# Kernel optimization log

Hardware: AMD Instinct MI355X
Metric: run time of the kernel (lower is better)

## Reference

```python
"""One inference step of a hybrid diffusion / flow-matching backbone (DEPTH = 2 layers).
The context is an un-noised prefix of the same trunk: context tokens and latent tokens
use the same weights. Context tokens are modulated by c_ctx and read only context
tokens. Latent tokens are modulated by c and read all context tokens plus latent tokens.

Even layers: one combined input projection feeds two parallel head groups, then one
output projection.
  - Bidirectional Mamba-2 SSD heads: centred depthwise conv on x/B/C, grouped B/C,
    chunked scan, SiLU gate, gated RMSNorm.
  - 2-D neighbourhood attention heads: min(8,ROWS) x 16 clamped grid window, learned
    2-D relative-position bias, plus all context keys in the same softmax.
Odd layers: one combined input projection feeds two parallel groups, then one output
projection.
  - Bidirectional S5 groups: 16 channels -> one 64-dim complex-diagonal state, ZOH,
    associative scan, Re(C x) + D u, then GELU + GLU.
  - FNet groups: real part of the orthonormal 2-D DFT over (positions, group channels).
Every layer is followed by a SwiGLU FFN. adaLN shift/scale/gate come from SiLU(cond)
through a per-layer linear map. One final RMSNorm closes both streams.

Inputs:
  x_prompt    (BATCH, SEQ, D_MODEL)          context tokens of new requests
  x_sample    (DEC_BATCH, DEC_SEQ, D_MODEL)  latent tokens (grid width GRID_W)
  cache_na_k  (DEC_BATCH, N_EVEN, PAST_LEN, NA_HEADS, NA_HEAD_DIM)
  cache_na_v  (DEC_BATCH, N_EVEN, PAST_LEN, NA_HEADS, NA_HEAD_DIM)
  state_ssd   (DEC_BATCH, N_EVEN, 2, SSD_HEADS, SSD_HEAD_DIM, SSD_STATE)
              direction 0 = forward, 1 = backward
  state_s5    (DEC_BATCH, N_ODD, 2, S5_GROUPS, S5_STATE, 2)
              direction axis; last axis = (real, imag)
  c           (DEC_BATCH, D_MODEL)
  c_ctx       (D_MODEL,)
  followed by the weights.
Returns the tuple
  (y_prompt        (BATCH, SEQ, D_MODEL),
   y_sample        (DEC_BATCH, DEC_SEQ, D_MODEL),
   new_cache_na_k  (BATCH, N_EVEN, SEQ, NA_HEADS, NA_HEAD_DIM),
   new_cache_na_v  (BATCH, N_EVEN, SEQ, NA_HEADS, NA_HEAD_DIM),
   new_state_ssd   (BATCH, N_EVEN, 2, SSD_HEADS, SSD_HEAD_DIM, SSD_STATE),
   new_state_s5    (BATCH, N_ODD, 2, S5_GROUPS, S5_STATE, 2)).
"""
import math
import jax
import jax.numpy as jnp
from jax import lax

D_MODEL = 1024
BATCH = 32
SEQ = 256
DEPTH = 2
DEC_BATCH = 8
DEC_SEQ = 2048
PAST_LEN = 256

GRID_W = 64
EPS = 1e-6
N_EVEN = (DEPTH + 1) // 2
N_ODD = DEPTH // 2

SSD_HEADS = 8
SSD_HEAD_DIM = 64
SSD_WIDTH = SSD_HEADS * SSD_HEAD_DIM
SSD_GROUPS = 2
SSD_HPG = SSD_HEADS // SSD_GROUPS
SSD_STATE = 64
SSD_GN = SSD_GROUPS * SSD_STATE
SSD_XBC = SSD_WIDTH + 2 * SSD_GN
SSD_CHUNK = 128
CONV_W = 5

NA_HEADS = 8
NA_HEAD_DIM = 64
NA_WIDTH = NA_HEADS * NA_HEAD_DIM
NA_ROWS = 8
NA_COLS = 16
NA_SCALE = NA_HEAD_DIM ** -0.5
CTX_BLOCK = 128

O_XBC = SSD_WIDTH
O_DT = O_XBC + SSD_XBC
O_Q = O_DT + SSD_HEADS
O_K = O_Q + NA_WIDTH
O_V = O_K + NA_WIDTH
EVEN_IN = O_V + NA_WIDTH
EVEN_MIX = SSD_WIDTH + NA_WIDTH

S5_GROUP_CH = 16
S5_GROUPS = 32
S5_WIDTH = S5_GROUPS * S5_GROUP_CH
S5_STATE = 64

FNET_GROUP_CH = 64
FNET_GROUPS = 8
FNET_WIDTH = FNET_GROUPS * FNET_GROUP_CH
ODD_IN = S5_WIDTH + FNET_WIDTH

FFN_HIDDEN = -(-8 * D_MODEL // (3 * 256)) * 256


def rmsnorm(x, g):
    xf = x.astype(jnp.float32)
    y = xf * lax.rsqrt(jnp.mean(xf * xf, axis=-1, keepdims=True) + EPS)
    return (y * g.astype(jnp.float32)).astype(x.dtype)


def adaln(cond, w, b):
    m = jax.nn.silu(cond) @ w + b
    return jnp.split(m, 6, axis=-1)


def modulate(h, shift, scale):
    return h * (1 + scale[:, None]) + shift[:, None]


def swiglu(h, w1, w3, w2):
    return (jax.nn.silu(h @ w1) * (h @ w3)) @ w2


def dwconv(x, w, bias):
    ch = x.shape[-1]
    y = lax.conv_general_dilated(
        x, w[:, None, :].astype(x.dtype), window_strides=(1,),
        padding=[(CONV_W // 2, CONV_W // 2)],
        dimension_numbers=('NWC', 'WIO', 'NWC'), feature_group_count=ch)
    return y + bias.astype(x.dtype)


def ssd_scan(x, dt, a, bmat, cmat, s0):
    f32 = jnp.float32
    b, L, H, P = x.shape
    N = bmat.shape[-1]
    Q = SSD_CHUNK
    nc = L // Q
    xdt = (x.astype(f32) * dt[..., None]).reshape(b, nc, Q, H, P)
    bc = bmat.astype(f32).reshape(b, nc, Q, H, N)
    cc = cmat.astype(f32).reshape(b, nc, Q, H, N)
    cum = jnp.cumsum((dt * a).reshape(b, nc, Q, H), axis=2)
    causal = jnp.tril(jnp.ones((Q, Q), dtype=bool))[None, None, :, :, None]
    seg = cum[:, :, :, None, :] - cum[:, :, None, :, :]
    decay = jnp.exp(jnp.where(causal, seg, -jnp.inf))
    cb = jnp.einsum('bcihn,bcjhn->bcijh', cc, bc)
    y_diag = jnp.einsum('bcijh,bcjhp->bcihp', cb * decay, xdt)
    to_end = jnp.exp(cum[:, :, -1:, :] - cum)
    chunk_states = jnp.einsum('bcjhn,bcjh,bcjhp->bchpn', bc, to_end, xdt)
    chunk_decay = jnp.exp(cum[:, :, -1, :])

    def step(s, inp):
        cs, cd = inp
        return s * cd[:, :, None, None] + cs, s

    s_final, s_in = lax.scan(
        step, s0.astype(f32),
        (jnp.moveaxis(chunk_states, 1, 0), jnp.moveaxis(chunk_decay, 1, 0)))
    s_in = jnp.moveaxis(s_in, 0, 1)
    y_off = jnp.einsum('bcihn,bchpn,bcih->bcihp', cc, s_in, jnp.exp(cum))
    return (y_diag + y_off).reshape(b, L, H, P), s_final


def ssd_mixer(z, xbc, dt_raw, conv_w, conv_b, a_log, dt_bias, d_skip, norm_g, s0):
    f32 = jnp.float32
    b, L, _ = z.shape
    xbc = jax.nn.silu(dwconv(xbc, conv_w, conv_b))
    xs = xbc[..., :SSD_WIDTH].reshape(b, L, SSD_HEADS, SSD_HEAD_DIM)
    bm = jnp.repeat(
        xbc[..., SSD_WIDTH:SSD_WIDTH + SSD_GN].reshape(b, L, SSD_GROUPS, SSD_STATE),
        SSD_HPG, axis=2)
    cm = jnp.repeat(
        xbc[..., SSD_WIDTH + SSD_GN:].reshape(b, L, SSD_GROUPS, SSD_STATE),
        SSD_HPG, axis=2)
    y = d_skip.astype(f32)[:, None] * xs.astype(f32)
    finals = []
    for d in range(2):
        dt = jax.nn.softplus(dt_raw.astype(f32) + dt_bias[d].astype(f32))
        a = -jnp.exp(a_log[d].astype(f32))
        if d == 0:
            yd, sf = ssd_scan(xs, dt, a, bm, cm, s0[:, 0])
        else:
            yd, sf = ssd_scan(
                jnp.flip(xs, 1), jnp.flip(dt, 1), a,
                jnp.flip(bm, 1), jnp.flip(cm, 1), s0[:, 1])
            yd = jnp.flip(yd, 1)
        y = y + yd
        finals.append(sf)
    y = y.reshape(b, L, SSD_WIDTH) * jax.nn.silu(z.astype(f32))
    y = rmsnorm(y, norm_g)
    return y.astype(z.dtype), jnp.stack(finals, axis=1)


def ctx_attention(q, k, v):
    b, Lc, H, Dh = q.shape
    nb = Lc // CTX_BLOCK
    qb = jnp.moveaxis(q.reshape(b, nb, CTX_BLOCK, H, Dh), 1, 0)

    def blk(qi):
        s = jnp.einsum('bqhd,bkhd->bhqk', qi, k).astype(jnp.float32) * NA_SCALE
        p = jax.nn.softmax(s, axis=-1).astype(v.dtype)
        return jnp.einsum('bhqk,bkhd->bqhd', p, v)

    o = lax.map(blk, qb)
    return jnp.moveaxis(o, 0, 1).reshape(b, Lc, H * Dh)


def latent_na(q, k, v, k_ctx, v_ctx, rpb):
    b, L, H, Dh = q.shape
    rows = L // GRID_W
    kr = min(NA_ROWS, rows)
    qg = q.reshape(b, rows, GRID_W, H, Dh)
    kg = k.reshape(b, rows, GRID_W, H, Dh)
    vg = v.reshape(b, rows, GRID_W, H, Dh)
    col = jnp.arange(GRID_W)
    cs = jnp.clip(col - NA_COLS // 2, 0, GRID_W - NA_COLS)
    col_ok = (col[None, :] >= cs[:, None]) & (col[None, :] < cs[:, None] + NA_COLS)
    dc_idx = jnp.clip(col[None, :] - col[:, None] + NA_COLS - 1, 0, 2 * NA_COLS - 2)
    rpb32 = rpb.astype(jnp.float32)

    def row_block(r):
        rs = jnp.clip(r - kr // 2, 0, rows - kr)
        qr = lax.dynamic_index_in_dim(qg, r, axis=1, keepdims=False)
        kb = lax.dynamic_slice_in_dim(kg, rs, kr, axis=1)
        vb = lax.dynamic_slice_in_dim(vg, rs, kr, axis=1)
        dr_idx = rs + jnp.arange(kr) - r + NA_ROWS - 1
        bias = rpb32[:, dr_idx][:, :, dc_idx]
        s_loc = (jnp.einsum('bqhd,bikhd->bhqik', qr, kb).astype(jnp.float32) * NA_SCALE
                 + jnp.transpose(bias, (0, 2, 1, 3))[None])
        s_loc = jnp.where(col_ok[None, None, :, None, :], s_loc, -jnp.inf)
        s_loc = s_loc.reshape(b, H, GRID_W, kr * GRID_W)
        s_ctx = jnp.einsum('bqhd,bkhd->bhqk', qr, k_ctx).astype(jnp.float32) * NA_SCALE
        p = jax.nn.softmax(jnp.concatenate([s_loc, s_ctx], axis=-1), axis=-1).astype(v.dtype)
        p_loc = p[..., :kr * GRID_W].reshape(b, H, GRID_W, kr, GRID_W)
        return (jnp.einsum('bhqik,bikhd->bqhd', p_loc, vb)
                + jnp.einsum('bhqk,bkhd->bqhd', p[..., kr * GRID_W:], v_ctx))

    o = lax.map(row_block, jnp.arange(rows))
    return jnp.moveaxis(o, 0, 1).reshape(b, L, H * Dh)


def even_project(h, w_in):
    b, L, _ = h.shape
    p = h @ w_in
    heads = lambda t: t.reshape(b, L, NA_HEADS, NA_HEAD_DIM)
    return (p[..., :O_XBC], p[..., O_XBC:O_DT], p[..., O_DT:O_Q],
            heads(p[..., O_Q:O_K]), heads(p[..., O_K:O_V]), heads(p[..., O_V:]))


def even_context(h, w_in, conv_w, conv_b, a_log, dt_bias, d_skip, ssd_g, w_out):
    z, xbc, dt_raw, q, k, v = even_project(h, w_in)
    s0 = jnp.zeros((h.shape[0], 2, SSD_HEADS, SSD_HEAD_DIM, SSD_STATE), jnp.float32)
    y_ssd, st = ssd_mixer(z, xbc, dt_raw, conv_w, conv_b, a_log, dt_bias, d_skip, ssd_g, s0)
    o_na = ctx_attention(q, k, v)
    return jnp.concatenate([y_ssd, o_na.astype(y_ssd.dtype)], axis=-1) @ w_out, k, v, st


def even_latent(h, w_in, conv_w, conv_b, a_log, dt_bias, d_skip, ssd_g, rpb, w_out,
                k_ctx, v_ctx, s0):
    z, xbc, dt_raw, q, k, v = even_project(h, w_in)
    y_ssd, _ = ssd_mixer(z, xbc, dt_raw, conv_w, conv_b, a_log, dt_bias, d_skip, ssd_g, s0)
    o_na = latent_na(q, k, v, k_ctx.astype(k.dtype), v_ctx.astype(v.dtype), rpb)
    return jnp.concatenate([y_ssd, o_na.astype(y_ssd.dtype)], axis=-1) @ w_out


def s5_discretize(lam_re, lam_im, log_step):
    step = jnp.exp(log_step)[:, None]
    mag = jnp.exp(lam_re * step)
    a_re = mag * jnp.cos(lam_im * step)
    a_im = mag * jnp.sin(lam_im * step)
    den = lam_re * lam_re + lam_im * lam_im
    k_re = ((a_re - 1) * lam_re + a_im * lam_im) / den
    k_im = (a_im * lam_re - (a_re - 1) * lam_im) / den
    return a_re, a_im, k_re, k_im


def s5_scan(a_re, a_im, bu_re, bu_im, s0_re, s0_im):
    bu_re = bu_re.at[:, 0].add(a_re * s0_re - a_im * s0_im)
    bu_im = bu_im.at[:, 0].add(a_re * s0_im + a_im * s0_re)
    ar = jnp.broadcast_to(a_re, bu_re.shape)
    ai = jnp.broadcast_to(a_im, bu_im.shape)

    def combine(e1, e2):
        a1r, a1i, b1r, b1i = e1
        a2r, a2i, b2r, b2i = e2
        return (a1r * a2r - a1i * a2i, a1r * a2i + a1i * a2r,
                a2r * b1r - a2i * b1i + b2r, a2r * b1i + a2i * b1r + b2i)

    _, _, xr, xi = lax.associative_scan(combine, (ar, ai, bu_re, bu_im), axis=1)
    return xr, xi


def s5_mixer(u, lam_re, lam_im, log_step, b_re, b_im, c_re, c_im, d_skip, glu_w, glu_b, s0):
    f32 = jnp.float32
    b, L, _ = u.shape
    uf = u.astype(f32)
    ug = uf.reshape(b, L, S5_GROUPS, S5_GROUP_CH)
    br, bi, cr, ci = (t.astype(f32) for t in (b_re, b_im, c_re, c_im))
    s0 = s0.astype(f32)
    y = uf * d_skip.astype(f32)
    finals = []
    for d in range(2):
        a_re, a_im, k_re, k_im = s5_discretize(
            lam_re[d].astype(f32), lam_im[d].astype(f32), log_step[d].astype(f32))
        bb_re = k_re[..., None] * br - k_im[..., None] * bi
        bb_im = k_re[..., None] * bi + k_im[..., None] * br
        ud = ug if d == 0 else jnp.flip(ug, axis=1)
        bu_re = jnp.einsum('blgc,gpc->blgp', ud, bb_re)
        bu_im = jnp.einsum('blgc,gpc->blgp', ud, bb_im)
        xr, xi = s5_scan(a_re, a_im, bu_re, bu_im, s0[:, d, ..., 0], s0[:, d, ..., 1])
        finals.append(jnp.stack([xr[:, -1], xi[:, -1]], axis=-1))
        if d == 1:
            xr, xi = jnp.flip(xr, axis=1), jnp.flip(xi, axis=1)
        y = y + (jnp.einsum('gcp,blgp->blgc', cr, xr)
                 - jnp.einsum('gcp,blgp->blgc', ci, xi)).reshape(b, L, S5_WIDTH)
    g = jax.nn.gelu(y)
    out = g * jax.nn.sigmoid(g @ glu_w.astype(f32) + glu_b.astype(f32))
    return out.astype(u.dtype), jnp.stack(finals, axis=1)


def fnet_mixer(u):
    b, L, _ = u.shape
    ug = u.astype(jnp.float32).reshape(b, L, FNET_GROUPS, FNET_GROUP_CH)
    f = jnp.fft.fftn(ug, axes=(1, 3), norm='ortho').real
    return f.reshape(b, L, FNET_WIDTH).astype(u.dtype)


def odd_mixer(h, w_in, lam_re, lam_im, log_step, b_re, b_im, c_re, c_im, d_skip, glu_w,
              glu_b, w_out, s0):
    p = h @ w_in
    y_s5, st = s5_mixer(p[..., :S5_WIDTH], lam_re, lam_im, log_step, b_re, b_im, c_re,
                        c_im, d_skip, glu_w, glu_b, s0)
    y_f = fnet_mixer(p[..., S5_WIDTH:])
    return jnp.concatenate([y_s5, y_f], axis=-1) @ w_out, st


def setup_inputs(seed: int = 0) -> dict:
    key = jax.random.key(seed)
    ks = iter(jax.random.split(key, 64))
    f32 = jnp.float32
    nrm = lambda shape, s: jax.random.normal(next(ks), shape, f32) * s
    D = D_MODEL
    F = FFN_HIDDEN
    E = N_EVEN
    O = N_ODD
    dt0 = jnp.exp(jax.random.uniform(next(ks), (E, 2, SSD_HEADS), f32,
                                     minval=math.log(1e-3), maxval=math.log(1e-1)))
    dt_bias = dt0 + jnp.log(-jnp.expm1(-dt0))
    a_log = jnp.log(jax.random.uniform(next(ks), (E, 2, SSD_HEADS), f32, minval=1.0, maxval=16.0))
    n = jnp.arange(S5_STATE, dtype=f32)
    lam_re = -0.5 + nrm((O, 2, S5_GROUPS, S5_STATE), 0.01)
    lam_im = math.pi * n + nrm((O, 2, S5_GROUPS, S5_STATE), 0.01)
    log_step = jax.random.uniform(next(ks), (O, 2, S5_GROUPS), f32,
                                  minval=math.log(1e-3), maxval=math.log(1e-1))
    return {
        'x_prompt': nrm((BATCH, SEQ, D), 1.0),
        'x_sample': nrm((DEC_BATCH, DEC_SEQ, D), 1.0),
        'cache_na_k': nrm((DEC_BATCH, E, PAST_LEN, NA_HEADS, NA_HEAD_DIM), 1.0),
        'cache_na_v': nrm((DEC_BATCH, E, PAST_LEN, NA_HEADS, NA_HEAD_DIM), 1.0),
        'state_ssd': nrm((DEC_BATCH, E, 2, SSD_HEADS, SSD_HEAD_DIM, SSD_STATE), 0.5),
        'state_s5': nrm((DEC_BATCH, O, 2, S5_GROUPS, S5_STATE, 2), 0.5),
        'c': nrm((DEC_BATCH, D), 1.0),
        'c_ctx': nrm((D,), 1.0),
        'mod_w': nrm((DEPTH, D, 6 * D), 0.5 * D ** -0.5),
        'mod_b': nrm((DEPTH, 6 * D), 0.02),
        'norm1_g': 1.0 + nrm((DEPTH, D), 0.02),
        'norm2_g': 1.0 + nrm((DEPTH, D), 0.02),
        'ffn_w1': nrm((DEPTH, D, F), D ** -0.5),
        'ffn_w3': nrm((DEPTH, D, F), D ** -0.5),
        'ffn_w2': nrm((DEPTH, F, D), F ** -0.5),
        'final_g': 1.0 + nrm((D,), 0.02),
        'ev_w_in': nrm((E, D, EVEN_IN), D ** -0.5),
        'ev_conv_w': nrm((E, CONV_W, SSD_XBC), CONV_W ** -0.5),
        'ev_conv_b': nrm((E, SSD_XBC), 0.02),
        'ev_a_log': a_log,
        'ev_dt_bias': dt_bias,
        'ev_d_skip': 1.0 + nrm((E, SSD_HEADS), 0.1),
        'ev_ssd_norm_g': 1.0 + nrm((E, SSD_WIDTH), 0.02),
        'ev_rpb': nrm((E, NA_HEADS, 2 * NA_ROWS - 1, 2 * NA_COLS - 1), 0.1),
        'ev_w_out': nrm((E, EVEN_MIX, D), EVEN_MIX ** -0.5),
        'od_w_in': nrm((O, D, ODD_IN), D ** -0.5),
        'od_lam_re': lam_re,
        'od_lam_im': lam_im,
        'od_log_step': log_step,
        'od_b_re': nrm((O, S5_GROUPS, S5_STATE, S5_GROUP_CH), (2 * S5_GROUP_CH) ** -0.5),
        'od_b_im': nrm((O, S5_GROUPS, S5_STATE, S5_GROUP_CH), (2 * S5_GROUP_CH) ** -0.5),
        'od_c_re': nrm((O, S5_GROUPS, S5_GROUP_CH, S5_STATE), S5_STATE ** -0.5),
        'od_c_im': nrm((O, S5_GROUPS, S5_GROUP_CH, S5_STATE), S5_STATE ** -0.5),
        'od_d_skip': nrm((O, S5_WIDTH), 0.5),
        'od_glu_w': nrm((O, S5_WIDTH, S5_WIDTH), S5_WIDTH ** -0.5),
        'od_glu_b': nrm((O, S5_WIDTH), 0.02),
        'od_w_out': nrm((O, ODD_IN, D), ODD_IN ** -0.5),
    }


def reference(x_prompt, x_sample, cache_na_k, cache_na_v, state_ssd, state_s5, c, c_ctx,
              mod_w, mod_b, norm1_g, norm2_g, ffn_w1, ffn_w3, ffn_w2, final_g,
              ev_w_in, ev_conv_w, ev_conv_b, ev_a_log, ev_dt_bias, ev_d_skip, ev_ssd_norm_g,
              ev_rpb, ev_w_out, od_w_in, od_lam_re, od_lam_im, od_log_step, od_b_re, od_b_im,
              od_c_re, od_c_im, od_d_skip, od_glu_w, od_glu_b, od_w_out):
    xc = x_prompt
    xl = x_sample
    new_k, new_v, new_ssd, new_s5 = [], [], [], []
    for i in range(DEPTH):
        j = i // 2
        mc = adaln(c_ctx[None], mod_w[i], mod_b[i])
        ml = adaln(c, mod_w[i], mod_b[i])
        hc = modulate(rmsnorm(xc, norm1_g[i]), mc[0], mc[1])
        hl = modulate(rmsnorm(xl, norm1_g[i]), ml[0], ml[1])
        if i % 2 == 0:
            oc, kc, vc, sc = even_context(
                hc, ev_w_in[j], ev_conv_w[j], ev_conv_b[j], ev_a_log[j], ev_dt_bias[j],
                ev_d_skip[j], ev_ssd_norm_g[j], ev_w_out[j])
            ol = even_latent(
                hl, ev_w_in[j], ev_conv_w[j], ev_conv_b[j], ev_a_log[j], ev_dt_bias[j],
                ev_d_skip[j], ev_ssd_norm_g[j], ev_rpb[j], ev_w_out[j],
                cache_na_k[:, j], cache_na_v[:, j], state_ssd[:, j])
            new_k.append(kc)
            new_v.append(vc)
            new_ssd.append(sc)
        else:
            zero = jnp.zeros((xc.shape[0], 2, S5_GROUPS, S5_STATE, 2), jnp.float32)
            oc, sc = odd_mixer(
                hc, od_w_in[j], od_lam_re[j], od_lam_im[j], od_log_step[j], od_b_re[j],
                od_b_im[j], od_c_re[j], od_c_im[j], od_d_skip[j], od_glu_w[j], od_glu_b[j],
                od_w_out[j], zero)
            ol, _ = odd_mixer(
                hl, od_w_in[j], od_lam_re[j], od_lam_im[j], od_log_step[j], od_b_re[j],
                od_b_im[j], od_c_re[j], od_c_im[j], od_d_skip[j], od_glu_w[j], od_glu_b[j],
                od_w_out[j], state_s5[:, j])
            new_s5.append(sc)
        xc = xc + mc[2][:, None] * oc.astype(xc.dtype)
        xl = xl + ml[2][:, None] * ol.astype(xl.dtype)
        hc = modulate(rmsnorm(xc, norm2_g[i]), mc[3], mc[4])
        hl = modulate(rmsnorm(xl, norm2_g[i]), ml[3], ml[4])
        xc = xc + mc[5][:, None] * swiglu(hc, ffn_w1[i], ffn_w3[i], ffn_w2[i])
        xl = xl + ml[5][:, None] * swiglu(hl, ffn_w1[i], ffn_w3[i], ffn_w2[i])
    y_prompt = rmsnorm(xc, final_g)
    y_sample = rmsnorm(xl, final_g)
    new_cache_na_k = jnp.stack(new_k, axis=1)
    new_cache_na_v = jnp.stack(new_v, axis=1)
    new_state_ssd = jnp.stack(new_ssd, axis=1)
    new_state_s5 = jnp.stack(new_s5, axis=1)
    return (y_prompt, y_sample, new_cache_na_k, new_cache_na_v, new_state_ssd, new_state_s5)
```

## Files before the change

### kernel.hip

```cpp
#include <hip/hip_runtime.h>
#include <hip/hip_cooperative_groups.h>
#include <cstdio>
#include <cstdint>
namespace cg = cooperative_groups;

#ifndef MK_MODE
#define MK_MODE 0
#endif

#define LAS __attribute__((address_space(3)))
typedef unsigned short bf16;
typedef short bf16x8 __attribute__((ext_vector_type(8)));
typedef float f32x4 __attribute__((ext_vector_type(4)));
typedef unsigned u32x4 __attribute__((ext_vector_type(4)));
typedef unsigned u32x2 __attribute__((ext_vector_type(2)));

constexpr int D = 1024, TC = 8192, TL = 16384, T = 24576, FF = 2816;
constexpr int PLD = 2816;
constexpr int PZ = 0, PQ = 512, PX = 1024, PK = 1792, PV = 2304;
constexpr int NPH = 20;
constexpr int LDS_BYTES = 147456;
constexpr int SLOT_OFF = LDS_BYTES - 64;
constexpr size_t MiB = 1u << 20;
constexpr size_t WS_CTL = 0, CTL_BYTES = 524288, WS_BAR = 4096;
constexpr size_t WS_MODV = 64 * 1024;
constexpr size_t WS_DT = 1 * MiB;
constexpr size_t WS_WEVIN = 2 * MiB;
constexpr size_t WS_WEVOUT = 8 * MiB;
constexpr size_t WS_WODIN = 10 * MiB;
constexpr size_t WS_WODOUT = 13 * MiB;
constexpr size_t WS_WGLU = 15 * MiB;
constexpr size_t WS_DFTC = 15 * MiB + 512 * 1024;
constexpr size_t WS_WFUP = 16 * MiB;
constexpr size_t WS_WFDN = 27 * MiB;
constexpr size_t WS_WBS = 33 * MiB;
constexpr size_t WS_WWY = 37 * MiB;
constexpr size_t WS_DFTL = 45 * MiB;
constexpr size_t WS_R1 = 62 * MiB;
constexpr size_t WS_R2 = 110 * MiB;
constexpr size_t WS_END = 242 * MiB;
constexpr size_t R2_A2 = 0, R2_ZTL = 48 * MiB, R2_ZTC = 80 * MiB, R2_G5 = 96 * MiB;
constexpr size_t O_K = 25165824, O_V = 29360128, O_SSD = 33554432, O_S5 = 35651584;

struct Args { const float* in[37]; float* out; unsigned char* ws; int ph_lo, ph_hi; };

__device__ __forceinline__ unsigned f2bf(float f) { unsigned u = __builtin_bit_cast(unsigned, f); return (u + 0x7fffu + ((u >> 16) & 1u)) >> 16; }
__device__ __forceinline__ unsigned pk2(float lo, float hi) { return f2bf(lo) | (f2bf(hi) << 16); }
__device__ __forceinline__ float bflo(unsigned u) { return __builtin_bit_cast(float, u << 16); }
__device__ __forceinline__ float bfhi(unsigned u) { return __builtin_bit_cast(float, u & 0xffff0000u); }
__device__ __forceinline__ unsigned cvt_pk_bf16(float lo, float hi) { unsigned r; asm volatile("v_cvt_pk_bf16_f32 %0, %1, %2" : "=v"(r) : "v"(lo), "v"(hi)); return r; }
__device__ __forceinline__ u32x4 pack8(f32x4 a, f32x4 b) { u32x4 w; w.x = cvt_pk_bf16(a[0], a[1]); w.y = cvt_pk_bf16(a[2], a[3]); w.z = cvt_pk_bf16(b[0], b[1]); w.w = cvt_pk_bf16(b[2], b[3]); return w; }
__device__ __forceinline__ float silu_f(float x) { return x / (1.f + __expf(-x)); }
__device__ __forceinline__ float sigmoid_f(float x) { return 1.f / (1.f + __expf(-x)); }
__device__ __forceinline__ float gelu_tanh(float x) { const float u = 0.7978845608028654f * (x + 0.044715f * x * x * x); const float t = 1.f - 2.f / (__expf(2.f * u) + 1.f); return 0.5f * x * (1.f + t); }
__device__ __forceinline__ float wave_sum(float v) {
#pragma unroll
    for (int o = 1; o < 64; o <<= 1) v += __shfl_xor(v, o);
    return v;
}
__device__ __forceinline__ int mod_row(int row) { return row < TC ? 0 : 1 + ((row - TC) >> 11); }
#define LDS_WAIT() asm volatile("s_waitcnt lgkmcnt(0)" ::: "memory")
__device__ __forceinline__ int opaque_tid() { int t = threadIdx.x; asm volatile("" : "+v"(t)); return t; }
__device__ __forceinline__ f32x4 mma16(bf16x8 a, bf16x8 b, f32x4 c) { return __builtin_amdgcn_mfma_f32_16x16x32_bf16(a, b, c, 0, 0, 0); }
__device__ __forceinline__ bf16x8 ldfrag(const bf16* base, int stride, int lane, int ks) { return *(const bf16x8*)(base + (lane & 15) * stride + ks * 32 + (lane >> 4) * 8); }

namespace pg8 {
constexpr int BM = 256, BK = 64, HALF = 128, HTB = HALF * BK * 2, NXCD = 8, WGM = 8;
__host__ __device__ __forceinline__ int lds_byte(int r, int c) { const int st = (r >> 4) * 2 + (c >> 5), rr = r & 15, cc = c & 31, ob = rr * 64 + cc * 2; return st * 1024 + (ob ^ (((ob >> 9) & 1) << 5)); }
__host__ __device__ __forceinline__ void stage_rc(int b, int& R, int& C) { const int st = b / 1024, sb = b % 1024, swz = sb ^ (((sb >> 9) & 1) << 5); R = (st >> 1) * 16 + swz / 64; C = (st & 1) * 32 + (swz % 64) / 2; }
__host__ __device__ __forceinline__ int perm32(int rho) { const int n = rho >> 4, i = rho & 15; return 8 * (i >> 2) + 4 * n + (i & 3); }
struct Unit { int pm, pn; };
struct Gemm { const bf16* A; const bf16* Bt; int K, lda, ldb; };
struct StaticOrder {
    int nM, nN, nwg, G, c;
    __device__ void init(int M, int N, int G_, int c_) { nM = M / BM; nN = N / BM; nwg = nM * nN; G = G_; c = c_; }
    __device__ bool next(int i, Unit& u) const {
        const long L = (long)i * G + c; if (L >= nwg) return false;
        int wgid = (int)L; { const int q = nwg / NXCD, r = nwg % NXCD, xcd = wgid % NXCD, off = wgid / NXCD; wgid = (xcd < r ? xcd * (q + 1) : r * (q + 1) + (xcd - r) * q) + off; }
        const int nig = WGM * nN, gid = wgid / nig, fm = gid * WGM, gsz = (nM - fm) < WGM ? (nM - fm) : WGM;
        u.pm = fm + ((wgid % nig) % gsz); u.pn = (wgid % nig) / gsz; return true;
    }
};
struct SchedS5 {
    int G, c, nunits;
    __device__ bool next(int i, Unit& u) const { const long L = (long)i * G + c; if (L >= nunits) return false; u.pm = (int)L; u.pn = (int)L / 6; return true; }
};
template <class F> struct Epi8 {
    static constexpr bool PERM = true;
    F f;
    __device__ __forceinline__ void operator()(const f32x4 (&acc)[2][2][4][2], const Unit& u, int wr, int wc, int fr, int fq) const {
#pragma unroll
        for (int ai = 0; ai < 2; ++ai)
#pragma unroll
            for (int m = 0; m < 4; ++m) { const int row = u.pm * BM + ai * HALF + wr * 64 + m * 16 + fr;
#pragma unroll
                for (int bj = 0; bj < 2; ++bj) { const int col0 = u.pn * BM + bj * HALF + wc * 32 + 8 * fq; f(row, col0, acc[ai][bj][m][0], acc[ai][bj][m][1]); } }
    }
};

template <class Epi, class Sched>
__device__ __forceinline__ void gemm_phase(LAS unsigned char* lds, const Gemm g, const Sched& S, const Epi& E) {
    const int tid = opaque_tid(), wid = __builtin_amdgcn_readfirstlane(tid >> 6), lane = tid & 63, wr = wid >> 2, wc = wid & 3, fr = lane & 15, fq = lane >> 4;
    const int K = g.K, nt = K / BK;
    unsigned voffA[2], voffB[2];
#pragma unroll
    for (int i = 0; i < 2; ++i) { int R, C; stage_rc(tid * 16 + i * 8192, R, C); const int Rb = (R & ~31) + perm32(R & 31);
        voffA[i] = (unsigned)(R * g.lda + C) * 2u; voffB[i] = (unsigned)(Rb * g.ldb + C) * 2u; }
    const size_t kstep = (size_t)(BK * 2);
    const size_t hstepA = (size_t)HALF * g.lda * 2, hstepB = (size_t)HALF * g.ldb * 2;
    const size_t tstepA = 2 * hstepA, tstepB = 2 * hstepB;
    const unsigned ldsw = (unsigned)wid * 1024u;
    const int aoff = lds_byte(wr * 64 + fr, fq * 8), boff = lds_byte(wc * 32 + fr, fq * 8);
#define PG8_SA(b, h) (((b) * 2 + (h)) * HTB)
#define PG8_SB(b, h) ((4 + (b) * 2 + (h)) * HTB)
#define PG8_STAGE(bufoff, gbase, voff) do { _Pragma("unroll") for (int _i = 0; _i < 2; ++_i) \
        __builtin_amdgcn_global_load_lds((const unsigned*)((const char*)(gbase) + (voff)[_i]), (LAS unsigned*)(lds + (bufoff) + ldsw + _i * 8192), 16, 0, 0); } while (0)
#define PG8_LDA(dst, b, h) do { _Pragma("unroll") for (int m = 0; m < 4; ++m) _Pragma("unroll") for (int k = 0; k < 2; ++k) dst[m][k] = *(const LAS bf16x8*)(lds + PG8_SA(b, h) + aoff + m * 2048 + k * 1024); } while (0)
#define PG8_LDB(dst, b, h) do { _Pragma("unroll") for (int n = 0; n < 2; ++n) _Pragma("unroll") for (int k = 0; k < 2; ++k) dst[n][k] = *(const LAS bf16x8*)(lds + PG8_SB(b, h) + boff + n * 2048 + k * 1024); } while (0)
#define PG8_MMA(ai, bj, At, Bt) do { __builtin_amdgcn_s_setprio(1); _Pragma("unroll") for (int m = 0; m < 4; ++m) _Pragma("unroll") for (int n = 0; n < 2; ++n) _Pragma("unroll") for (int k = 0; k < 2; ++k) \
        acc[ai][bj][m][n] = __builtin_amdgcn_mfma_f32_16x16x32_bf16(Bt[n][k], At[m][k], acc[ai][bj][m][n], 0, 0, 0); __builtin_amdgcn_s_setprio(0); } while (0)
#define PG8_WAIT_V(n) asm volatile("s_waitcnt vmcnt(" #n ")" ::: "memory")
#define PG8_WAIT_L(n) asm volatile("s_waitcnt lgkmcnt(" #n ")" ::: "memory")
#define PG8_BAR __builtin_amdgcn_s_barrier()
#define PG8_SCHED __builtin_amdgcn_sched_barrier(0)
    Unit cur, nxt; int ui = 0;
    if (!S.next(0, cur)) return;
    f32x4 acc[2][2][4][2];
#pragma unroll
    for (int a = 0; a < 2; ++a)
#pragma unroll
        for (int b = 0; b < 2; ++b)
#pragma unroll
            for (int m = 0; m < 4; ++m)
#pragma unroll
                for (int n = 0; n < 2; ++n) acc[a][b][m][n] = (f32x4){0.f, 0.f, 0.f, 0.f};
    bf16x8 At[4][2], B0[2][2], B1[2][2];
    const char* cA = (const char*)g.A + (size_t)cur.pm * tstepA; const char* cB = (const char*)g.Bt + (size_t)cur.pn * tstepB;
    PG8_STAGE(PG8_SB(0, 0), cB, voffB); PG8_STAGE(PG8_SB(0, 1), cB + hstepB, voffB); PG8_STAGE(PG8_SA(0, 0), cA, voffA); PG8_STAGE(PG8_SA(0, 1), cA + hstepA, voffA);
    if (wr == 1) PG8_BAR;
    PG8_WAIT_V(2); PG8_BAR;
    PG8_STAGE(PG8_SB(1, 0), cB + kstep, voffB); PG8_STAGE(PG8_SA(1, 0), cA + kstep, voffA); PG8_STAGE(PG8_SB(1, 1), cB + hstepB + kstep, voffB);
    PG8_WAIT_V(6); PG8_BAR;
    for (;;) {
        const bool has_next = S.next(ui + 1, nxt);
        const char* nA = has_next ? (const char*)g.A + (size_t)nxt.pm * tstepA : cA; const char* nB = has_next ? (const char*)g.Bt + (size_t)nxt.pn * tstepB : cB;
        for (int t = 0; t < nt; t += 2) {
            const bool last = (t == nt - 2);
            const char* a1 = cA + (size_t)(t + 1) * kstep;
            const char* a2 = last ? nA : cA + (size_t)(t + 2) * kstep; const char* b2 = last ? nB : cB + (size_t)(t + 2) * kstep;
            const char* a3 = a2 + kstep; const char* b3 = b2 + kstep;
            PG8_LDB(B0, 0, 0); PG8_LDB(B1, 0, 1); PG8_SCHED; PG8_LDA(At, 0, 0); PG8_STAGE(PG8_SA(1, 1), a1 + hstepA, voffA);
            PG8_WAIT_V(8); PG8_WAIT_L(0); PG8_BAR; PG8_MMA(0, 0, At, B0); PG8_MMA(0, 1, At, B1); PG8_BAR; PG8_SCHED;
            PG8_LDA(At, 0, 1); PG8_STAGE(PG8_SB(0, 0), b2, voffB); PG8_STAGE(PG8_SB(0, 1), b2 + hstepB, voffB); PG8_STAGE(PG8_SA(0, 0), a2, voffA);
            PG8_WAIT_V(8); PG8_WAIT_L(0); PG8_BAR; PG8_MMA(1, 0, At, B0); PG8_MMA(1, 1, At, B1); PG8_BAR; PG8_SCHED;
            PG8_LDB(B0, 1, 0); PG8_LDB(B1, 1, 1); PG8_SCHED; PG8_LDA(At, 1, 0); PG8_STAGE(PG8_SA(0, 1), a2 + hstepA, voffA);
            PG8_WAIT_V(8); PG8_WAIT_L(0); PG8_BAR; PG8_MMA(0, 0, At, B0); PG8_MMA(0, 1, At, B1); PG8_BAR; PG8_SCHED;
            PG8_LDA(At, 1, 1); PG8_STAGE(PG8_SB(1, 0), b3, voffB); PG8_STAGE(PG8_SB(1, 1), b3 + hstepB, voffB); PG8_STAGE(PG8_SA(1, 0), a3, voffA);
            PG8_WAIT_V(8); PG8_WAIT_L(0); PG8_BAR; PG8_MMA(1, 0, At, B0); PG8_MMA(1, 1, At, B1); PG8_BAR; PG8_SCHED;
        }
        if (wr == 0) PG8_BAR;
        { const int t2 = opaque_tid(); const int w2 = __builtin_amdgcn_readfirstlane(t2 >> 6); E(acc, cur, w2 >> 2, w2 & 3, t2 & 15, (t2 & 63) >> 4); }
        if (!has_next) break;
#pragma unroll
        for (int a = 0; a < 2; ++a)
#pragma unroll
            for (int b = 0; b < 2; ++b)
#pragma unroll
                for (int m = 0; m < 4; ++m)
#pragma unroll
                    for (int n = 0; n < 2; ++n) acc[a][b][m][n] = (f32x4){0.f, 0.f, 0.f, 0.f};
        cur = nxt; cA = nA; cB = nB; ++ui;
        if (wr == 1) PG8_BAR;
    }
    PG8_WAIT_V(0);
    PG8_BAR;
#undef PG8_SA
#undef PG8_SB
#undef PG8_STAGE
#undef PG8_LDA
#undef PG8_LDB
#undef PG8_MMA
#undef PG8_WAIT_V
#undef PG8_WAIT_L
#undef PG8_BAR
#undef PG8_SCHED
}
}

struct EInProj0 { bf16* PROJ; float* DT; float* outk; float* outv;
    __device__ __forceinline__ void operator()(int row, int col, f32x4 v0, f32x4 v1) const {
        if (col < 2816) {
            if (col >= PQ && col < PX) { v0 = v0 * 0.125f; v1 = v1 * 0.125f; }
            *(u32x4*)(PROJ + (size_t)row * PLD + col) = pack8(v0, v1);
            if (row < TC && col >= PK) { float* o = (col < PV) ? outk + (size_t)row * 512 + (col - PK) : outv + (size_t)row * 512 + (col - PV); *(f32x4*)o = v0; *(f32x4*)(o + 4) = v1; }
        } else if (col == 2816) { float* o = DT + (size_t)row * 8; *(f32x4*)o = v0; *(f32x4*)(o + 4) = v1; }
    } };
struct EResid { const float* xp; const float* xs; float* XR; const float* gate; int first;
    __device__ __forceinline__ void operator()(int row, int col, f32x4 v0, f32x4 v1) const {
        const float* g = gate + mod_row(row) * 6144 + col;
        const float* b = first ? (row < TC ? xp + (size_t)row * D : xs + (size_t)(row - TC) * D) + col : XR + (size_t)row * D + col;
        const f32x4 g0 = *(const f32x4*)g, g1 = *(const f32x4*)(g + 4), b0 = *(const f32x4*)b, b1 = *(const f32x4*)(b + 4);
        float* o = XR + (size_t)row * D + col; *(f32x4*)o = b0 + g0 * v0; *(f32x4*)(o + 4) = b1 + g1 * v1;
    } };
struct ESwiglu { bf16* G;
    __device__ __forceinline__ void operator()(int row, int col, f32x4 v0, f32x4 v1) const {
        u32x2 w; w.x = cvt_pk_bf16(silu_f(v0[0]) * v1[0], silu_f(v0[1]) * v1[1]); w.y = cvt_pk_bf16(silu_f(v0[2]) * v1[2], silu_f(v0[3]) * v1[3]);
        *(u32x2*)(G + (size_t)row * FF + (col >> 1)) = w;
    } };
struct EInProj1 { bf16* A2; bf16* ZTL; bf16* ZTC;
    __device__ __forceinline__ void operator()(int row, int col, f32x4 v0, f32x4 v1) const {
        if (col < 512) { const int g = col >> 4, cc = col & 15, ch = row >> 4, j = row & 15;
            *(u32x4*)(A2 + ((size_t)(g * 1536 + ch)) * 512 + j * 16 + cc) = pack8(v0, v1);
        } else { const int cs = (col - 512) >> 9, n = (col - 512) & 511; bf16* p; size_t st;
            if (row < TC) { const int b = row >> 8, l = row & 255; p = ZTC + ((size_t)(b * 512 + n)) * 512 + cs * 256 + l; st = 512; }
            else { const int r2 = row - TC, b = r2 >> 11, l = r2 & 2047; p = ZTL + ((size_t)(b * 512 + n)) * 4096 + cs * 2048 + l; st = 4096; }
#pragma unroll
            for (int e = 0; e < 4; ++e) { p[(size_t)e * st] = (bf16)f2bf(v0[e]); p[(size_t)(e + 4) * st] = (bf16)f2bf(v1[e]); }
        }
    } };
struct ESloc { float* S;
    __device__ __forceinline__ void operator()(int row, int col, f32x4 v0, f32x4 v1) const { float* o = S + (size_t)row * 256 + (col & 255); *(f32x4*)o = v0; *(f32x4*)(o + 4) = v1; } };
struct EY { bf16* G5;
    __device__ __forceinline__ void operator()(int row, int col, f32x4 v0, f32x4 v1) const {
        const int g = row / 1536, ch = row - g * 1536, c2 = col & 255, i = c2 >> 4, cc = c2 & 15;
        f32x4 a, b;
#pragma unroll
        for (int e = 0; e < 4; ++e) { a[e] = gelu_tanh(v0[e]); b[e] = gelu_tanh(v1[e]); }
        *(u32x4*)(G5 + (size_t)(ch * 16 + i) * 512 + g * 16 + cc) = pack8(a, b);
    } };
struct EGlu { const bf16* G5; const float* bias; bf16* MIX2;
    __device__ __forceinline__ void operator()(int row, int col, f32x4 v0, f32x4 v1) const {
        const u32x4 gr = *(const u32x4*)(G5 + (size_t)row * 512 + col); const f32x4 b0 = *(const f32x4*)(bias + col), b1 = *(const f32x4*)(bias + col + 4);
        f32x4 a, b;
        a[0] = bflo(gr.x) * sigmoid_f(v0[0] + b0[0]); a[1] = bfhi(gr.x) * sigmoid_f(v0[1] + b0[1]); a[2] = bflo(gr.y) * sigmoid_f(v0[2] + b0[2]); a[3] = bfhi(gr.y) * sigmoid_f(v0[3] + b0[3]);
        b[0] = bflo(gr.z) * sigmoid_f(v1[0] + b1[0]); b[1] = bfhi(gr.z) * sigmoid_f(v1[1] + b1[1]); b[2] = bflo(gr.w) * sigmoid_f(v1[2] + b1[2]); b[3] = bfhi(gr.w) * sigmoid_f(v1[3] + b1[3]);
        *(u32x4*)(MIX2 + (size_t)row * D + col) = pack8(a, b);
    } };
struct EFnetL { bf16* MIX2;
    __device__ __forceinline__ void operator()(int row, int col, f32x4 v0, f32x4 v1) const { const int b = col >> 9, n = col & 511; *(u32x4*)(MIX2 + (size_t)(TC + b * 2048 + row) * D + 512 + n) = pack8(v0, v1); } };
struct EFnetC { bf16* MIX2;
    __device__ __forceinline__ void operator()(int row, int col, f32x4 v0, f32x4 v1) const { const int b = col >> 9, n = col & 511; *(u32x4*)(MIX2 + (size_t)(b * 256 + row) * D + 512 + n) = pack8(v0, v1); } };

__device__ __forceinline__ int evin_dst(int n) {
    if (n < 512) return n;
    if (n < 1280) return n - 512 + PX;
    if (n < 1288) return n - 1280 + 2816;
    if (n < 1800) return n - 1288 + PQ;
    if (n < 2312) return n - 1800 + PK;
    return n - 2312 + PV;
}
template <int MODE> __device__ __forceinline__ int dst_row(int n) {
    if (MODE == 0) return n;
    if (MODE == 1) return evin_dst(n);
    if (MODE == 2) return 8 * (n >> 2) + (n & 3);
    return 8 * (n >> 2) + 4 + (n & 3);
}
template <int MODE> __device__ __forceinline__ void transpose_item(const float* W, int K, int N, int ldw, bf16* WT, float* scr, int item, int lane) {
    const int nblk = (N + 127) >> 7, kb = item / nblk, nb = item - kb * nblk, k0 = 32 * kb, n0 = 128 * nb;
    const int nn = n0 + 4 * (lane & 31); const bool ok = nn < N;
    f32x4 v[16];
#pragma unroll
    for (int i = 0; i < 16; ++i) { const int kk = 2 * i + (lane >> 5); v[i] = ok ? *(const f32x4*)(W + (size_t)(k0 + kk) * ldw + nn) : (f32x4){0.f, 0.f, 0.f, 0.f}; }
#pragma unroll
    for (int i = 0; i < 16; ++i) { const int kk = 2 * i + (lane >> 5); float* s = scr + kk * 129 + 4 * (lane & 31); s[0] = v[i][0]; s[1] = v[i][1]; s[2] = v[i][2]; s[3] = v[i][3]; }
    LDS_WAIT(); asm volatile("" ::: "memory");
#pragma unroll
    for (int j = 0; j < 2; ++j) { const int n = lane + 64 * j;
        if (n0 + n < N) { const float* s = scr + n; bf16* o = WT + (size_t)dst_row<MODE>(n0 + n) * K + k0;
#pragma unroll
            for (int q = 0; q < 4; ++q) { u32x4 w; w.x = pk2(s[(8 * q) * 129], s[(8 * q + 1) * 129]); w.y = pk2(s[(8 * q + 2) * 129], s[(8 * q + 3) * 129]); w.z = pk2(s[(8 * q + 4) * 129], s[(8 * q + 5) * 129]); w.w = pk2(s[(8 * q + 6) * 129], s[(8 * q + 7) * 129]);
                *(u32x4*)(o + 8 * q) = w; } } }
    LDS_WAIT(); asm volatile("" ::: "memory");
}
template <int MODE> __device__ __forceinline__ void transpose_all(const float* W, int K, int N, int ldw, bf16* WT, float* scr, int gw, int NGW, int lane) {
    const int nitems = (K >> 5) * ((N + 127) >> 7);
    for (int it = gw; it < nitems; it += NGW) transpose_item<MODE>(W, K, N, ldw, WT, scr, it, lane);
}
__device__ __forceinline__ void fold_item(const float* W, bf16* WT, float* scr, int item, int lane) {
    const int g = item >> 6, k0 = (item & 63) * 16;
    for (int i = 0; i < 16; ++i) scr[i * 65 + lane] = W[(size_t)(k0 + i) * 1024 + 512 + g * 64 + lane];
    scr[16 * 65 + lane] = cospif(lane * (1.f / 32.f)) * 0.125f; scr[16 * 65 + 64 + lane] = sinpif(lane * (1.f / 32.f)) * 0.125f;
    LDS_WAIT(); asm volatile("" ::: "memory");
    float ac[16], as[16];
#pragma unroll
    for (int kk = 0; kk < 16; ++kk) { ac[kk] = 0.f; as[kk] = 0.f; }
    for (int c = 0; c < 64; ++c) { const int idx = (c * lane) & 63; const float ct = scr[16 * 65 + idx], st = scr[16 * 65 + 64 + idx];
#pragma unroll
        for (int kk = 0; kk < 16; ++kk) { const float w = scr[kk * 65 + c]; ac[kk] += w * ct; as[kk] += w * st; } }
    bf16* oc = WT + (size_t)(512 + g * 64 + lane) * 1024 + k0; bf16* os = WT + (size_t)(1024 + g * 64 + lane) * 1024 + k0;
#pragma unroll
    for (int q = 0; q < 2; ++q) {
        u32x4 a, b; a.x = pk2(ac[8 * q], ac[8 * q + 1]); a.y = pk2(ac[8 * q + 2], ac[8 * q + 3]); a.z = pk2(ac[8 * q + 4], ac[8 * q + 5]); a.w = pk2(ac[8 * q + 6], ac[8 * q + 7]);
        b.x = pk2(as[8 * q], as[8 * q + 1]); b.y = pk2(as[8 * q + 2], as[8 * q + 3]); b.z = pk2(as[8 * q + 4], as[8 * q + 5]); b.w = pk2(as[8 * q + 6], as[8 * q + 7]);
        *(u32x4*)(oc + 8 * q) = a; *(u32x4*)(os + 8 * q) = b; }
    LDS_WAIT(); asm volatile("" ::: "memory");
}
__device__ __forceinline__ void cpow(float lre, float lim, float step, float e, float& re, float& im) {
    const float mag = __expf(e * lre * step); float tr = e * (lim * step * 0.15915494309189535f); tr -= floorf(tr);
    re = mag * cospif(2.f * tr); im = mag * sinpif(2.f * tr);
}
__device__ __forceinline__ void s5_k(float lre, float lim, float step, float& kr, float& ki) {
    const float zr = lre * step, zi = lim * step;
    if (zr * zr + zi * zi < 0.01f) {
        float pr = 1.f, pi = 0.f, sr = 1.f, si = 0.f; const float inv[4] = {0.5f, 1.f / 6.f, 1.f / 24.f, 1.f / 120.f};
#pragma unroll
        for (int q = 0; q < 4; ++q) { const float nr = pr * zr - pi * zi, ni = pr * zi + pi * zr; pr = nr; pi = ni; sr += pr * inv[q]; si += pi * inv[q]; }
        kr = step * sr; ki = step * si;
    } else { float ar, ai; cpow(lre, lim, step, 1.f, ar, ai); ar -= 1.f; const float den = lre * lre + lim * lim; kr = (ar * lre + ai * lim) / den; ki = (ai * lre - ar * lim) / den; }
}

__device__ __forceinline__ void prologue(const Args& A, unsigned char* lds) {
    const int tid = opaque_tid(), lane = tid & 63, wave = tid >> 6, G = gridDim.x;
    const int gw = blockIdx.x * 8 + wave, NGW = G * 8;
    const int gt = blockIdx.x * 512 + tid, NGT = G * 512;
    unsigned char* ws = A.ws;
    float* scr = (float*)(lds + wave * 17408);
    for (int item = blockIdx.x; item < 384; item += G) {
        const int layer = item / 192, rem = item - layer * 192, n0 = (rem >> 2) * 128, kq = rem & 3;
        float* sc = (float*)lds;
        float* red = (float*)(lds + 9216);
        __syncthreads();
        for (int i = tid; i < 9 * 256; i += 512) { const int r = i >> 8, k = kq * 256 + (i & 255); const float v = r == 0 ? A.in[7][k] : A.in[6][(r - 1) * 1024 + k]; sc[i] = silu_f(v); }
        const float* W = A.in[8] + ((size_t)layer * 1024 + kq * 256 + wave * 32) * 6144 + n0 + 2 * lane;
        float wx[32], wy[32];
#pragma unroll
        for (int u = 0; u < 32; ++u) { const float* p = W + (size_t)u * 6144; wx[u] = p[0]; wy[u] = p[1]; }
        __syncthreads();
        float ax[9], ay[9];
#pragma unroll
        for (int r = 0; r < 9; ++r) { ax[r] = 0.f; ay[r] = 0.f; }
#pragma unroll
        for (int u = 0; u < 32; ++u)
#pragma unroll
            for (int r = 0; r < 9; ++r) { const float s = sc[r * 256 + wave * 32 + u]; ax[r] += s * wx[u]; ay[r] += s * wy[u]; }
#pragma unroll
        for (int r = 0; r < 9; ++r) { red[(wave * 9 + r) * 128 + 2 * lane] = ax[r]; red[(wave * 9 + r) * 128 + 2 * lane + 1] = ay[r]; }
        __syncthreads();
        for (int i = tid; i < 9 * 128; i += 512) { const int r = i >> 7, l = i & 127; float s = kq == 0 ? A.in[9][layer * 6144 + n0 + l] : 0.f;
#pragma unroll
            for (int w = 0; w < 8; ++w) s += red[(w * 9 + r) * 128 + l];
            atomicAdd(((float*)(ws + WS_MODV)) + (layer * 9 + r) * 6144 + n0 + l, s); }
    }
    __syncthreads();
    transpose_all<1>(A.in[16], 1024, 2824, 2824, (bf16*)(ws + WS_WEVIN), scr, gw, NGW, lane);
    transpose_all<0>(A.in[24], 1024, 1024, 1024, (bf16*)(ws + WS_WEVOUT), scr, gw, NGW, lane);
    transpose_all<0>(A.in[25], 1024, 512, 1024, (bf16*)(ws + WS_WODIN), scr, gw, NGW, lane);
    transpose_all<0>(A.in[36], 1024, 1024, 1024, (bf16*)(ws + WS_WODOUT), scr, gw, NGW, lane);
    transpose_all<0>(A.in[34], 512, 512, 512, (bf16*)(ws + WS_WGLU), scr, gw, NGW, lane);
    transpose_all<2>(A.in[12], 1024, 2816, 2816, (bf16*)(ws + WS_WFUP), scr, gw, NGW, lane);
    transpose_all<3>(A.in[13], 1024, 2816, 2816, (bf16*)(ws + WS_WFUP), scr, gw, NGW, lane);
    transpose_all<0>(A.in[14], 2816, 1024, 1024, (bf16*)(ws + WS_WFDN), scr, gw, NGW, lane);
    for (int it = gw; it < 512; it += NGW) fold_item(A.in[25], (bf16*)(ws + WS_WODIN), scr, it, lane);
    { u32x4* z = (u32x4*)(ws + WS_WEVIN + (size_t)2824 * 1024 * 2); const int n16 = 248 * 1024 * 2 / 16; for (int i = gt; i < n16; i += NGT) z[i] = (u32x4){0u, 0u, 0u, 0u}; }
    { bf16* DL = (bf16*)(ws + WS_DFTL); const float sc = 0.02209708691207961f;
      for (int i = gt; i < 2048 * 256; i += NGT) { const int k = i >> 8, l0 = (i & 255) * 8; float c[8], s[8];
#pragma unroll
        for (int e = 0; e < 8; ++e) { const int m = (k * (l0 + e)) & 2047; const float x = m * (1.f / 1024.f); c[e] = cospif(x) * sc; s[e] = -sinpif(x) * sc; }
        u32x4 a, b; a.x = pk2(c[0], c[1]); a.y = pk2(c[2], c[3]); a.z = pk2(c[4], c[5]); a.w = pk2(c[6], c[7]); b.x = pk2(s[0], s[1]); b.y = pk2(s[2], s[3]); b.z = pk2(s[4], s[5]); b.w = pk2(s[6], s[7]);
        *(u32x4*)(DL + (size_t)k * 4096 + l0) = a; *(u32x4*)(DL + (size_t)k * 4096 + 2048 + l0) = b; }
      bf16* DC = (bf16*)(ws + WS_DFTC); const float sc2 = 0.0625f;
      for (int i = gt; i < 256 * 32; i += NGT) { const int k = i >> 5, l0 = (i & 31) * 8; float c[8], s[8];
#pragma unroll
        for (int e = 0; e < 8; ++e) { const int m = (k * (l0 + e)) & 255; const float x = m * (1.f / 128.f); c[e] = cospif(x) * sc2; s[e] = -sinpif(x) * sc2; }
        u32x4 a, b; a.x = pk2(c[0], c[1]); a.y = pk2(c[2], c[3]); a.z = pk2(c[4], c[5]); a.w = pk2(c[6], c[7]); b.x = pk2(s[0], s[1]); b.y = pk2(s[2], s[3]); b.z = pk2(s[4], s[5]); b.w = pk2(s[6], s[7]);
        *(u32x4*)(DC + (size_t)k * 512 + l0) = a; *(u32x4*)(DC + (size_t)k * 512 + 256 + l0) = b; } }
    { const float* lamr = A.in[26]; const float* lami = A.in[27]; const float* lstep = A.in[28];
      const float* bre = A.in[29]; const float* bim = A.in[30]; const float* cre = A.in[31]; const float* cim = A.in[32]; const float* dsk = A.in[33];
      bf16* WY = (bf16*)(ws + WS_WWY); bf16* BS = (bf16*)(ws + WS_WBS);
      { float* Qr = (float*)lds; float* Qi = Qr + 2048; float* Tt = Qi + 2048;
        for (int item = blockIdx.x; item < 512; item += G) {
          const int g = item >> 4, tau = item & 15;
          __syncthreads();
#pragma unroll
          for (int q = 0; q < 4; ++q) { const int e = tid + 512 * q, d = e >> 10, p = (e >> 4) & 63, cp = e & 15;
              const float step = __expf(lstep[d * 32 + g]); const float lre = lamr[(d * 32 + g) * 64 + p], lim = lami[(d * 32 + g) * 64 + p];
              float kr, ki; s5_k(lre, lim, step, kr, ki); float pr, pi; cpow(lre, lim, step, (float)tau, pr, pi);
              const float br = bre[(g * 64 + p) * 16 + cp], bi = bim[(g * 64 + p) * 16 + cp];
              const float tbr = kr * br - ki * bi, tbi = kr * bi + ki * br;
              Qr[e] = pr * tbr - pi * tbi; Qi[e] = pr * tbi + pi * tbr; }
          __syncthreads();
          { const int d = tid >> 8, c = (tid >> 4) & 15, cp = tid & 15; float acc = 0.f;
            for (int p = 0; p < 64; ++p) acc += cre[(g * 16 + c) * 64 + p] * Qr[(d * 64 + p) * 16 + cp] - cim[(g * 16 + c) * 64 + p] * Qi[(d * 64 + p) * 16 + cp];
            Tt[tid] = acc; }
          __syncthreads();
          if (tid < 256) { const int c = tid >> 4, cp = tid & 15; const float t0 = Tt[tid], t1 = Tt[256 + tid];
              bf16* base = WY + (size_t)g * 256 * 512;
              if (tau == 0) { const float v = t0 + t1 + (c == cp ? dsk[g * 16 + c] : 0.f); for (int ii = 0; ii < 16; ++ii) base[(size_t)(ii * 16 + c) * 512 + ii * 16 + cp] = (bf16)f2bf(v); }
              else { for (int ii = tau; ii < 16; ++ii) base[(size_t)(ii * 16 + c) * 512 + (ii - tau) * 16 + cp] = (bf16)f2bf(t0);
                     for (int ii = 0; ii < 16 - tau; ++ii) base[(size_t)(ii * 16 + c) * 512 + (ii + tau) * 16 + cp] = (bf16)f2bf(t1); } }
        }
        __syncthreads(); }
      for (int i = gt; i < 32 * 16 * 16 * 128; i += NGT) {
          const int p = i & 63, d = (i >> 6) & 1, c = (i >> 7) & 15, ii = (i >> 11) & 15, g = i >> 15;
          const float step = __expf(lstep[d * 32 + g]); const float lre = lamr[(d * 32 + g) * 64 + p], lim = lami[(d * 32 + g) * 64 + p];
          float pr, pi; cpow(lre, lim, step, d == 0 ? (float)(ii + 1) : (float)(16 - ii), pr, pi);
          const float cr = cre[(g * 16 + c) * 64 + p], ci = cim[(g * 16 + c) * 64 + p];
          const float vr = cr * pr - ci * pi, vi = cr * pi + ci * pr;
          bf16* rowp = WY + ((size_t)g * 256 + ii * 16 + c) * 512 + 256 + d * 128;
          rowp[p] = (bf16)f2bf(vr); rowp[64 + p] = (bf16)f2bf(-vi);
      }
      for (int i = gt; i < 32 * 2 * 64 * 256; i += NGT) {
          const int cp = i & 15, j = (i >> 4) & 15, p = (i >> 8) & 63, d = (i >> 14) & 1, g = i >> 15;
          const float step = __expf(lstep[d * 32 + g]); const float lre = lamr[(d * 32 + g) * 64 + p], lim = lami[(d * 32 + g) * 64 + p];
          float kr, ki; s5_k(lre, lim, step, kr, ki); float pr, pi; cpow(lre, lim, step, d == 0 ? (float)(15 - j) : (float)j, pr, pi);
          const float br = bre[(g * 64 + p) * 16 + cp], bi = bim[(g * 64 + p) * 16 + cp];
          const float tbr = kr * br - ki * bi, tbi = kr * bi + ki * br;
          bf16* o = BS + ((size_t)g * 256 + d * 128 + p) * 256 + j * 16 + cp;
          o[0] = (bf16)f2bf(pr * tbr - pi * tbi); o[(size_t)64 * 256] = (bf16)f2bf(pr * tbi + pi * tbr);
      }
    }
}

__device__ __forceinline__ void norm_phase(const float* xp, const float* xs, const float* XR, int first, const float* gam, const float* shift, const float* scale, bf16* H) {
    const int tid_ = opaque_tid(); const int lane = tid_ & 63, gw = blockIdx.x * 8 + (tid_ >> 6), NGW = gridDim.x * 8;
    for (int row = gw; row < T; row += NGW) {
        const float* xr = first ? (row < TC ? xp + (size_t)row * D : xs + (size_t)(row - TC) * D) : XR + (size_t)row * D;
        f32x4 v[4]; float s = 0.f;
#pragma unroll
        for (int j = 0; j < 4; ++j) { v[j] = *(const f32x4*)(xr + 4 * lane + 256 * j); s += (v[j][0] * v[j][0] + v[j][1] * v[j][1]) + (v[j][2] * v[j][2] + v[j][3] * v[j][3]); }
        const float rstd = rsqrtf(wave_sum(s) * (1.f / D) + 1e-6f);
        const int mr = mod_row(row);
#pragma unroll
        for (int j = 0; j < 4; ++j) { const int c = 4 * lane + 256 * j; const f32x4 g = *(const f32x4*)(gam + c), sh = *(const f32x4*)(shift + mr * 6144 + c), sc = *(const f32x4*)(scale + mr * 6144 + c);
            const f32x4 y = v[j] * rstd * g * (sc + 1.f) + sh; u32x2 w; w.x = cvt_pk_bf16(y[0], y[1]); w.y = cvt_pk_bf16(y[2], y[3]); *(u32x2*)(H + (size_t)row * D + c) = w; }
    }
}
__device__ __forceinline__ void final_norm_phase(float* XR, const float* gam) {
    const int tid_ = opaque_tid(); const int lane = tid_ & 63, gw = blockIdx.x * 8 + (tid_ >> 6), NGW = gridDim.x * 8;
    for (int row = gw; row < T; row += NGW) {
        float* xr = XR + (size_t)row * D; f32x4 v[4]; float s = 0.f;
#pragma unroll
        for (int j = 0; j < 4; ++j) { v[j] = *(const f32x4*)(xr + 4 * lane + 256 * j); s += (v[j][0] * v[j][0] + v[j][1] * v[j][1]) + (v[j][2] * v[j][2] + v[j][3] * v[j][3]); }
        const float rstd = rsqrtf(wave_sum(s) * (1.f / D) + 1e-6f);
#pragma unroll
        for (int j = 0; j < 4; ++j) { const int c = 4 * lane + 256 * j; const f32x4 g = *(const f32x4*)(gam + c); *(f32x4*)(xr + c) = v[j] * rstd * g; }
    }
}
__device__ __forceinline__ void gate_phase(const bf16* YD, bf16* PROJ, const float* gam) {
    const int tid_ = opaque_tid(); const int lane = tid_ & 63, gw = blockIdx.x * 8 + (tid_ >> 6), NGW = gridDim.x * 8;
    for (int row = gw; row < T; row += NGW) {
        const u32x4 a = *(const u32x4*)(YD + (size_t)row * 512 + 8 * lane), b = *(const u32x4*)(YD + ((size_t)T + row) * 512 + 8 * lane), z = *(const u32x4*)(PROJ + (size_t)row * PLD + 8 * lane);
        float y[8];
        y[0] = (bflo(a.x) + bflo(b.x)) * silu_f(bflo(z.x)); y[1] = (bfhi(a.x) + bfhi(b.x)) * silu_f(bfhi(z.x));
        y[2] = (bflo(a.y) + bflo(b.y)) * silu_f(bflo(z.y)); y[3] = (bfhi(a.y) + bfhi(b.y)) * silu_f(bfhi(z.y));
        y[4] = (bflo(a.z) + bflo(b.z)) * silu_f(bflo(z.z)); y[5] = (bfhi(a.z) + bfhi(b.z)) * silu_f(bfhi(z.z));
        y[6] = (bflo(a.w) + bflo(b.w)) * silu_f(bflo(z.w)); y[7] = (bfhi(a.w) + bfhi(b.w)) * silu_f(bfhi(z.w));
        float s = 0.f;
#pragma unroll
        for (int e = 0; e < 8; ++e) s += y[e] * y[e];
        const float rstd = rsqrtf(wave_sum(s) * (1.f / 512.f) + 1e-6f);
        const f32x4 g0 = *(const f32x4*)(gam + 8 * lane), g1 = *(const f32x4*)(gam + 8 * lane + 4);
        u32x4 o; o.x = cvt_pk_bf16(y[0] * rstd * g0[0], y[1] * rstd * g0[1]); o.y = cvt_pk_bf16(y[2] * rstd * g0[2], y[3] * rstd * g0[3]);
        o.z = cvt_pk_bf16(y[4] * rstd * g1[0], y[5] * rstd * g1[1]); o.w = cvt_pk_bf16(y[6] * rstd * g1[2], y[7] * rstd * g1[3]);
        *(u32x4*)(PROJ + (size_t)row * PLD + 8 * lane) = o;
    }
}

__device__ __forceinline__ void ssd_item(const Args& A, unsigned char* lds, int item) {
    const int tid = opaque_tid(), lane = tid & 63, w = __builtin_amdgcn_readfirstlane(tid >> 6), fr = lane & 15, fq = lane >> 4;
    int seq, dir, h, L, tok0, nch; bool lat;
    if (item < 128) { lat = true; seq = item >> 4; dir = (item >> 3) & 1; h = item & 7; L = 2048; tok0 = TC + seq * 2048; nch = 16; }
    else { const int it = item - 128; lat = false; seq = it >> 4; dir = (it >> 3) & 1; h = it & 7; L = 256; tok0 = seq * 256; nch = 2; }
    const int g = h >> 2;
    bf16* Cm = (bf16*)lds; bf16* Bm = Cm + 128 * 72; bf16* XT = Bm + 128 * 72; bf16* BT = XT + 64 * 136; bf16* Mm = BT + 64 * 136; bf16* ST = Mm + 128 * 136;
    float* cum = (float*)(ST + 64 * 72); float* dtv = cum + 128; float* da = dtv + 128;
    const bf16* PROJ = (const bf16*)(A.ws + WS_R2); const float* DT = (const float*)(A.ws + WS_DT); bf16* YD = (bf16*)(A.ws + WS_R1);
    const float* convw = A.in[17]; const float* convb = A.in[18];
    const int pt = w >> 1, nt0 = 2 * (w & 1);
    f32x4 st[2];
#pragma unroll
    for (int q = 0; q < 2; ++q)
#pragma unroll
        for (int r = 0; r < 4; ++r) { const int p = 16 * pt + 4 * fq + r, n = 16 * (nt0 + q) + fr; st[q][r] = lat ? A.in[4][(size_t)((seq * 2 + dir) * 8 + h) * 4096 + p * 64 + n] : 0.f; }
    const float Aneg = -__expf(A.in[19][dir * 8 + h]); const float dtb = A.in[20][dir * 8 + h]; const float Dh = A.in[21][h];
    float* cwl = da + 128;
    for (int i = tid; i < 6 * 192; i += 512) { const int wv = i / 192, cc = i - wv * 192; const int ch = cc < 64 ? h * 64 + cc : (cc < 128 ? 512 + g * 64 + (cc - 64) : 640 + g * 64 + (cc - 128));
        cwl[i] = wv < 5 ? convw[wv * 768 + ch] : convb[ch]; }
    for (int c = 0; c < nch; ++c) {
        int tl = tid; asm volatile("" : "+v"(tl));
        float dav = 0.f;
        if (tid < 128) { const int j = tid; const int t = dir ? (L - 1 - (c * 128 + j)) : (c * 128 + j); const float x = DT[(size_t)(tok0 + t) * 8 + h] + dtb; const float dt = x > 20.f ? x : log1pf(__expf(x)); dtv[j] = dt; dav = dt * Aneg;
#pragma unroll
            for (int o = 1; o < 64; o <<= 1) { const float tv = __shfl_up(dav, o); if (lane >= o) dav += tv; }
            if (tid == 63) da[0] = dav; }
#pragma unroll
        for (int q = 0; q < 2; ++q)
#pragma unroll
            for (int r = 0; r < 4; ++r) ST[(16 * pt + 4 * fq + r) * 72 + 16 * (nt0 + q) + fr] = (bf16)f2bf(st[q][r]);
        u32x4 raw[2][5];
#define SSD_ISSUE(B0) do { _Pragma("unroll") for (int it = 0; it < 2; ++it) { const int idx = tl + 512 * (it + (B0)); const int j = idx / 24, cgp = idx - j * 24; const int t = dir ? (L - 1 - (c * 128 + j)) : (c * 128 + j); \
            const int ch = cgp < 8 ? h * 64 + cgp * 8 : (cgp < 16 ? 512 + g * 64 + (cgp - 8) * 8 : 640 + g * 64 + (cgp - 16) * 8); \
            _Pragma("unroll") for (int wv = 0; wv < 5; ++wv) { const int tt = min(max(t + wv - 2, 0), L - 1); raw[it][wv] = *(const u32x4*)(PROJ + (size_t)(tok0 + tt) * PLD + PX + ch); } } } while (0)
        SSD_ISSUE(0);
        __syncthreads();
        if (tid < 128) { if (tid >= 64) dav += da[0]; cum[tid] = dav; }
        __syncthreads();
        const float cl = cum[127];
        for (int bt = 0; bt < 3; ++bt) {
#pragma unroll
        for (int it = 0; it < 2; ++it) { const int idx = tl + 512 * (it + 2 * bt); const int j = idx / 24, cgp = idx - j * 24; const int t = dir ? (L - 1 - (c * 128 + j)) : (c * 128 + j);
            const int cc0 = cgp * 8;
            float acc[8];
            { const f32x4 b0 = *(const f32x4*)(cwl + 5 * 192 + cc0), b1 = *(const f32x4*)(cwl + 5 * 192 + cc0 + 4); acc[0] = b0[0]; acc[1] = b0[1]; acc[2] = b0[2]; acc[3] = b0[3]; acc[4] = b1[0]; acc[5] = b1[1]; acc[6] = b1[2]; acc[7] = b1[3]; }
#pragma unroll
            for (int wv = 0; wv < 5; ++wv) { const int tt = t + wv - 2; const float mk = (tt >= 0 && tt < L) ? 1.f : 0.f; const u32x4 rw = raw[it][wv];
                const f32x4 w0 = *(const f32x4*)(cwl + wv * 192 + cc0) * mk, w1 = *(const f32x4*)(cwl + wv * 192 + cc0 + 4) * mk;
                acc[0] += w0[0] * bflo(rw.x); acc[1] += w0[1] * bfhi(rw.x); acc[2] += w0[2] * bflo(rw.y); acc[3] += w0[3] * bfhi(rw.y);
                acc[4] += w1[0] * bflo(rw.z); acc[5] += w1[1] * bfhi(rw.z); acc[6] += w1[2] * bflo(rw.w); acc[7] += w1[3] * bfhi(rw.w); }
#pragma unroll
            for (int e = 0; e < 8; ++e) acc[e] = silu_f(acc[e]);
            if (cgp < 8) { const float dt = dtv[j];
#pragma unroll
                for (int e = 0; e < 8; ++e) XT[(cgp * 8 + e) * 136 + j] = (bf16)f2bf(acc[e] * dt); }
            else if (cgp < 16) { const float te = __expf(cl - cum[j]); const int n0 = (cgp - 8) * 8;
                u32x4 o; o.x = pk2(acc[0], acc[1]); o.y = pk2(acc[2], acc[3]); o.z = pk2(acc[4], acc[5]); o.w = pk2(acc[6], acc[7]); *(u32x4*)(Bm + j * 72 + n0) = o;
#pragma unroll
                for (int e = 0; e < 8; ++e) BT[(n0 + e) * 136 + j] = (bf16)f2bf(acc[e] * te); }
            else { const int n0 = (cgp - 16) * 8; u32x4 o; o.x = pk2(acc[0], acc[1]); o.y = pk2(acc[2], acc[3]); o.z = pk2(acc[4], acc[5]); o.w = pk2(acc[6], acc[7]); *(u32x4*)(Cm + j * 72 + n0) = o; }
        }
        if (bt < 2) SSD_ISSUE(2 * bt + 2);
        }
#undef SSD_ISSUE
        __syncthreads();
        {
            const bf16x8 af0 = ldfrag(Cm + 16 * w * 72, 72, lane, 0), af1 = ldfrag(Cm + 16 * w * 72, 72, lane, 1);
            for (int jt = 0; jt < 8; ++jt) { f32x4 acc = (f32x4){0.f, 0.f, 0.f, 0.f};
                acc = mma16(af0, ldfrag(Bm + 16 * jt * 72, 72, lane, 0), acc); acc = mma16(af1, ldfrag(Bm + 16 * jt * 72, 72, lane, 1), acc);
#pragma unroll
                for (int r = 0; r < 4; ++r) { const int i = 16 * w + 4 * fq + r, j = 16 * jt + fr; float v = (j <= i) ? acc[r] * __expf(cum[i] - cum[j]) : 0.f; if (dir == 0 && i == j) v += Dh / dtv[i]; Mm[i * 136 + j] = (bf16)f2bf(v); } }
        }
        __syncthreads();
        {
            f32x4 yd[4], yo[4];
#pragma unroll
            for (int q = 0; q < 4; ++q) { yd[q] = (f32x4){0.f, 0.f, 0.f, 0.f}; yo[q] = (f32x4){0.f, 0.f, 0.f, 0.f}; }
#pragma unroll
            for (int ks = 0; ks < 4; ++ks) { if (32 * ks <= 16 * w + 15) { const bf16x8 am = ldfrag(Mm + 16 * w * 136, 136, lane, ks);
#pragma unroll
                for (int q = 0; q < 4; ++q) yd[q] = mma16(am, ldfrag(XT + 16 * q * 136, 136, lane, ks), yd[q]); } }
#pragma unroll
            for (int ks = 0; ks < 2; ++ks) { const bf16x8 ac = ldfrag(Cm + 16 * w * 72, 72, lane, ks);
#pragma unroll
                for (int q = 0; q < 4; ++q) yo[q] = mma16(ac, ldfrag(ST + 16 * q * 72, 72, lane, ks), yo[q]); }
#pragma unroll
            for (int r = 0; r < 4; ++r) { const int i = 16 * w + 4 * fq + r; const float ec = __expf(cum[i]); const int t = dir ? (L - 1 - (c * 128 + i)) : (c * 128 + i);
                bf16* yp = YD + ((size_t)dir * T + tok0 + t) * 512 + h * 64 + fr;
#pragma unroll
                for (int q = 0; q < 4; ++q) yp[16 * q] = (bf16)f2bf(yd[q][r] + ec * yo[q][r]); }
        }
        {
            const float cd = __expf(cl);
#pragma unroll
            for (int q = 0; q < 2; ++q) st[q] = st[q] * cd;
#pragma unroll
            for (int ks = 0; ks < 4; ++ks) { const bf16x8 ax = ldfrag(XT + 16 * pt * 136, 136, lane, ks);
#pragma unroll
                for (int q = 0; q < 2; ++q) st[q] = mma16(ax, ldfrag(BT + 16 * (nt0 + q) * 136, 136, lane, ks), st[q]); }
        }
        __syncthreads();
    }
    if (!lat) {
#pragma unroll
        for (int q = 0; q < 2; ++q)
#pragma unroll
            for (int r = 0; r < 4; ++r) { const int p = 16 * pt + 4 * fq + r, n = 16 * (nt0 + q) + fr; A.out[O_SSD + (size_t)((seq * 2 + dir) * 8 + h) * 4096 + p * 64 + n] = st[q][r]; }
    }
}

template <int CTRL> __device__ __forceinline__ float dpp_f(float v) { return __builtin_bit_cast(float, __builtin_amdgcn_update_dpp(0, __builtin_bit_cast(int, v), CTRL, 0xF, 0xF, true)); }
__device__ __forceinline__ float red16_max(float v) { v = fmaxf(v, dpp_f<0xB1>(v)); v = fmaxf(v, dpp_f<0x4E>(v)); v = fmaxf(v, dpp_f<0x141>(v)); v = fmaxf(v, dpp_f<0x140>(v)); return v; }
__device__ __forceinline__ float red16_sum(float v) { v += dpp_f<0xB1>(v); v += dpp_f<0x4E>(v); v += dpp_f<0x141>(v); v += dpp_f<0x140>(v); return v; }
__device__ __forceinline__ void attn_pair(const Args& A, unsigned char* lds, int pairidx) {
    const int tid = opaque_tid(), half = __builtin_amdgcn_readfirstlane(tid >> 8), ht = tid & 255, lane = tid & 63, w = __builtin_amdgcn_readfirstlane((tid >> 6) & 3), fr = lane & 15, fq = lane >> 4;
    unsigned char* hl = lds + half * 49152;
    bf16* Ksb = (bf16*)hl; bf16* Vtb = Ksb + 2 * 64 * 72; bf16* Ps = Vtb + 2 * 64 * 72 + w * 16 * 72; float* rp = (float*)(hl + 46080);
    bf16* PROJ = (bf16*)(A.ws + WS_R2);
    const int item = pairidx * 2 + half;
    const bool lat = item < 2048;
    int b, h, r = 0, rs = 0, qtok0, ntiles;
    if (lat) { b = item >> 8; h = (item >> 5) & 7; r = item & 31; qtok0 = TC + b * 2048 + r * 64; rs = min(max(r - 4, 0), 24); ntiles = 12; }
    else { const int it = item - 2048; b = it >> 5; h = (it >> 2) & 7; const int qb = it & 3; qtok0 = b * 256 + qb * 64; ntiles = 4; }
    for (int i = ht; i < 465; i += 256) rp[i] = A.in[23][h * 465 + i];
    bf16x8 qf[2];
    { const bf16* qp = PROJ + (size_t)(qtok0 + 16 * w + fr) * PLD + PQ + h * 64 + fq * 8; qf[0] = *(const bf16x8*)qp; qf[1] = *(const bf16x8*)(qp + 32); }
    f32x4 o[4]; float m[4], l[4];
#pragma unroll
    for (int q = 0; q < 4; ++q) { o[q] = (f32x4){0.f, 0.f, 0.f, 0.f}; m[q] = -1e30f; l[q] = 0.f; }
    f32x4 pf[2][4];
#define ATT_PREFETCH(TI) do { _Pragma("unroll") for (int u_ = 0; u_ < 2; ++u_) { const int idx_ = ht + 256 * u_; const int key_ = idx_ >> 3, dc_ = idx_ & 7; \
        if (lat && (TI) >= 8) { const size_t off_ = (((size_t)b * 256 + ((TI) - 8) * 64 + key_) * 8 + h) * 64 + dc_ * 8; \
            pf[u_][0] = *(const f32x4*)(A.in[2] + off_); pf[u_][1] = *(const f32x4*)(A.in[2] + off_ + 4); pf[u_][2] = *(const f32x4*)(A.in[3] + off_); pf[u_][3] = *(const f32x4*)(A.in[3] + off_ + 4); } \
        else { const size_t tok_ = lat ? (size_t)(TC + b * 2048 + (rs + (TI)) * 64 + key_) : (size_t)(b * 256 + (TI) * 64 + key_); \
            pf[u_][0] = *(const f32x4*)(PROJ + tok_ * PLD + PK + h * 64 + dc_ * 8); pf[u_][1] = *(const f32x4*)(PROJ + tok_ * PLD + PV + h * 64 + dc_ * 8); } } } while (0)
    ATT_PREFETCH(0);
    for (int ti = 0; ti < ntiles; ++ti) {
        bf16* Ks = Ksb + (ti & 1) * 64 * 72; bf16* Vt = Vtb + (ti & 1) * 64 * 72;
#pragma unroll
        for (int u = 0; u < 2; ++u) { const int idx = ht + 256 * u; const int key = idx >> 3, dc = idx & 7; u32x4 kv, vv;
            if (lat && ti >= 8) { kv.x = pk2(pf[u][0][0], pf[u][0][1]); kv.y = pk2(pf[u][0][2], pf[u][0][3]); kv.z = pk2(pf[u][1][0], pf[u][1][1]); kv.w = pk2(pf[u][1][2], pf[u][1][3]);
                vv.x = pk2(pf[u][2][0], pf[u][2][1]); vv.y = pk2(pf[u][2][2], pf[u][2][3]); vv.z = pk2(pf[u][3][0], pf[u][3][1]); vv.w = pk2(pf[u][3][2], pf[u][3][3]); }
            else { kv = __builtin_bit_cast(u32x4, pf[u][0]); vv = __builtin_bit_cast(u32x4, pf[u][1]); }
            *(u32x4*)(Ks + key * 72 + dc * 8) = kv;
            bf16* vt = Vt + (dc * 8) * 72 + key;
            vt[0] = (bf16)(vv.x & 0xffff); vt[72] = (bf16)(vv.x >> 16); vt[144] = (bf16)(vv.y & 0xffff); vt[216] = (bf16)(vv.y >> 16);
            vt[288] = (bf16)(vv.z & 0xffff); vt[360] = (bf16)(vv.z >> 16); vt[432] = (bf16)(vv.w & 0xffff); vt[504] = (bf16)(vv.w >> 16); }
        if (ti + 1 < ntiles) ATT_PREFETCH(ti + 1);
        __syncthreads();
        f32x4 s[4];
#pragma unroll
        for (int t = 0; t < 4; ++t) { s[t] = (f32x4){0.f, 0.f, 0.f, 0.f};
#pragma unroll
            for (int ks = 0; ks < 2; ++ks) s[t] = mma16(qf[ks], ldfrag(Ks + 16 * t * 72, 72, lane, ks), s[t]); }
        if (lat && ti < 8) { const int dr = rs + ti - r + 7;
#pragma unroll
            for (int t = 0; t < 4; ++t)
#pragma unroll
                for (int rr = 0; rr < 4; ++rr) { const int qc = 16 * w + 4 * fq + rr, kc = 16 * t + fr; const int cs = min(max(qc - 8, 0), 48); const bool ok = (kc >= cs) && (kc < cs + 16);
                    const int bi = min(max(kc - qc + 15, 0), 30); s[t][rr] = ok ? s[t][rr] + rp[dr * 31 + bi] : -1e30f; } }
#pragma unroll
        for (int rr = 0; rr < 4; ++rr) {
            float mx = red16_max(fmaxf(fmaxf(s[0][rr], s[1][rr]), fmaxf(s[2][rr], s[3][rr])));
            const float mn = fmaxf(m[rr], mx); const float al = __expf(m[rr] - mn); m[rr] = mn; float sum = 0.f;
#pragma unroll
            for (int t = 0; t < 4; ++t) { const float p = __expf(s[t][rr] - mn); s[t][rr] = p; sum += p; }
            sum = red16_sum(sum);
            l[rr] = l[rr] * al + sum;
#pragma unroll
            for (int q = 0; q < 4; ++q) o[q][rr] *= al;
        }
#pragma unroll
        for (int t = 0; t < 4; ++t)
#pragma unroll
            for (int rr = 0; rr < 4; ++rr) Ps[(4 * fq + rr) * 72 + 16 * t + fr] = (bf16)f2bf(s[t][rr]);
        LDS_WAIT(); asm volatile("" ::: "memory");
#pragma unroll
        for (int ks = 0; ks < 2; ++ks) { const bf16x8 pa = ldfrag(Ps, 72, lane, ks);
#pragma unroll
            for (int q = 0; q < 4; ++q) o[q] = mma16(pa, ldfrag(Vt + 16 * q * 72, 72, lane, ks), o[q]); }
    }
#undef ATT_PREFETCH
#pragma unroll
    for (int rr = 0; rr < 4; ++rr) { const float inv = 1.f / l[rr]; bf16* op = PROJ + (size_t)(qtok0 + 16 * w + 4 * fq + rr) * PLD + PQ + h * 64 + fr;
#pragma unroll
        for (int q = 0; q < 4; ++q) op[16 * q] = (bf16)f2bf(o[q][rr] * inv); }
}

__device__ __forceinline__ void s5_scan_phase(const Args& A) {
    const int gt = blockIdx.x * 512 + opaque_tid(), NGT = gridDim.x * 512;
    const float* Sloc = (const float*)(A.ws + WS_R1); bf16* A2 = (bf16*)(A.ws + WS_R2 + R2_A2);
    for (int idx = gt; idx < 163840; idx += NGT) {
        const bool lat = idx < 32768; const int i2 = lat ? idx : idx - 32768;
        const int b = i2 >> 12, rem = i2 & 4095, g = rem >> 7, d = (rem >> 6) & 1, p = rem & 63;
        const int nch = lat ? 128 : 16, chunk0 = lat ? 512 + b * 128 : b * 16, rowbase = g * 1536 + chunk0;
        const float step = __expf(A.in[28][d * 32 + g]); const float lre = A.in[26][(d * 32 + g) * 64 + p], lim = A.in[27][(d * 32 + g) * 64 + p];
        float ar, ai; cpow(lre, lim, step, 16.f, ar, ai);
        float sr = 0.f, si = 0.f;
        if (lat) { const float* s0 = A.in[5] + ((size_t)((b * 2 + d) * 32 + g) * 64 + p) * 2; sr = s0[0]; si = s0[1]; }
        for (int n0 = 0; n0 < nch; n0 += 16) {
            float xr[16], xi[16];
#pragma unroll
            for (int u = 0; u < 16; ++u) { const int n = d == 0 ? n0 + u : nch - 1 - (n0 + u); const float* sp = Sloc + (size_t)(rowbase + n) * 256 + d * 128 + p; xr[u] = sp[0]; xi[u] = sp[64]; }
#pragma unroll
            for (int u = 0; u < 16; ++u) { const int n = d == 0 ? n0 + u : nch - 1 - (n0 + u); bf16* ap = A2 + (size_t)(rowbase + n) * 512 + 256 + d * 128 + p;
                ap[0] = (bf16)f2bf(sr); ap[64] = (bf16)f2bf(si);
                const float nr = ar * sr - ai * si + xr[u], ni = ar * si + ai * sr + xi[u]; sr = nr; si = ni; }
        }
        if (!lat) { float* o = A.out + O_S5 + ((size_t)((b * 2 + d) * 32 + g) * 64 + p) * 2; o[0] = sr; o[1] = si; }
    }
}


#define XB_TMO      128
#define XB_XCNT(j)  (256  + 64 * (j))
#define XB_XSUB(j)  (1280 + 64 * (j))
#define XB_XGEN(j)  (2304 + 64 * (j))
#define XB_TOP      3328
#define XB_TOPGEN   3392
#define XB_SPIN_CAP (1u << 22)
__device__ __forceinline__ unsigned xb_ld(unsigned* p)              { return __hip_atomic_load(p, __ATOMIC_RELAXED, __HIP_MEMORY_SCOPE_AGENT); }
__device__ __forceinline__ unsigned xb_add(unsigned* p, unsigned v) { return __hip_atomic_fetch_add(p, v, __ATOMIC_RELAXED, __HIP_MEMORY_SCOPE_AGENT); }
__device__ __forceinline__ unsigned xb_xcc_id() { return (unsigned)__builtin_amdgcn_s_getreg((3 << 11) | 20) & 0xFu; }
#define XB_SPIN(cond, bar) do { unsigned _sp = 0; while (cond) { __builtin_amdgcn_s_sleep(1); \
    if ((++_sp & 255u) == 0u) { if (xb_ld(&(bar)[XB_TMO])) break; if (_sp > XB_SPIN_CAP) { atomicAdd(&(bar)[XB_TMO], 1u); break; } } } } while (0)
struct XcdBarrier { unsigned* bar; unsigned x; volatile unsigned* st; };
__device__ __forceinline__ XcdBarrier xcd_barrier_post(unsigned* bar, volatile unsigned* st) {
    XcdBarrier b; b.bar = bar; b.x = xb_xcc_id(); b.st = st;
    if (threadIdx.x == 0) (void)xb_add(&bar[XB_XCNT(b.x)], 1u);
    return b;
}
__device__ __forceinline__ void xcd_barrier_complete(unsigned* bar, unsigned x, unsigned& nloc, unsigned& nx) {
    const unsigned G = gridDim.x;
    unsigned sum, cnt, mine, sp = 0u;
    for (;;) {
        sum = 0u; cnt = 0u; mine = 0u;
#pragma unroll
        for (unsigned j = 0; j < 16; ++j) { const unsigned c = xb_ld(&bar[XB_XCNT(j)]); sum += c; cnt += (c > 0u) ? 1u : 0u; mine = (j == x) ? c : mine; }
        if (sum == G) break;
        __builtin_amdgcn_s_sleep(1);
        if ((++sp & 255u) == 0u) { if (xb_ld(&bar[XB_TMO])) break; if (sp > XB_SPIN_CAP) { atomicAdd(&bar[XB_TMO], 1u); break; } }
    }
    nloc = mine > 0u ? mine : 1u; nx = cnt > 0u ? cnt : 1u;
}
__device__ __forceinline__ void xcd_barrier(const XcdBarrier& b) {
    asm volatile("s_waitcnt vmcnt(0)" ::: "memory");
    __syncthreads();
    if (threadIdx.x == 0) {
        unsigned* bar = b.bar;
        __builtin_amdgcn_s_waitcnt(0);
        unsigned nloc = b.st[0], nx = b.st[1];
        if (nloc == 0u) { xcd_barrier_complete(bar, b.x, nloc, nx); b.st[0] = nloc; b.st[1] = nx; }
        const unsigned old = xb_add(&bar[XB_XSUB(b.x)], 1u);
        const unsigned gen = old / nloc;
        if (old + 1u == (gen + 1u) * nloc) {
            __builtin_amdgcn_fence(__ATOMIC_RELEASE, "agent");
            asm volatile("s_waitcnt vmcnt(0)" ::: "memory");
            const unsigned og = xb_add(&bar[XB_TOP], 1u);
            const unsigned tg = og / nx;
            if (og + 1u == (tg + 1u) * nx) xb_add(&bar[XB_TOPGEN], 1u);
            else XB_SPIN(xb_ld(&bar[XB_TOPGEN]) == tg, bar);
            __builtin_amdgcn_fence(__ATOMIC_ACQUIRE, "agent");
            xb_add(&bar[XB_XGEN(b.x)], 1u);
            asm volatile("s_waitcnt vmcnt(0)" ::: "memory");
        } else {
            XB_SPIN(xb_ld(&bar[XB_XGEN(b.x)]) == gen, bar);
            __builtin_amdgcn_fence(__ATOMIC_ACQUIRE, "agent");
            asm volatile("s_waitcnt vmcnt(0)" ::: "memory");
        }
    }
    __syncthreads();
}

__global__ void __launch_bounds__(512, 2) mk_fwd(Args A) {
    extern __shared__ __attribute__((aligned(16))) unsigned char lds[];
    cg::grid_group grid = cg::this_grid();
    const int G = gridDim.x, bx = blockIdx.x;
    unsigned char* ws = A.ws;
    LAS unsigned char* ldsl = (LAS unsigned char*)lds;
    const int lo = A.ph_lo, hi = A.ph_hi;
#define IN(k) (lo <= (k) && (k) < hi)
#define SEAM(k) do { if (IN(k) && IN((k) + 1)) { if ((k) == 0) grid.sync(); else xcd_barrier(xb); } } while (0)
    volatile unsigned* xst = (volatile unsigned*)(lds + SLOT_OFF + 16);
    if (threadIdx.x == 0) { xst[0] = 0u; xst[1] = 0u; }
    __syncthreads();
    XcdBarrier xb; xb.bar = (unsigned*)(ws + WS_BAR); xb.x = 0; xb.st = xst;
    if (hi - lo > 1) xb = xcd_barrier_post((unsigned*)(ws + WS_BAR), xst);
    float* XR = A.out;
    const float* MODV = (const float*)(ws + WS_MODV);
    bf16* H = (bf16*)(ws + WS_R1); bf16* PROJ = (bf16*)(ws + WS_R2); bf16* Gb = (bf16*)(ws + WS_R2);
    bf16* MIX2 = (bf16*)(ws + WS_R1); bf16* A2 = (bf16*)(ws + WS_R2 + R2_A2); bf16* ZTL = (bf16*)(ws + WS_R2 + R2_ZTL); bf16* ZTC = (bf16*)(ws + WS_R2 + R2_ZTC); bf16* G5 = (bf16*)(ws + WS_R2 + R2_G5);

    if (IN(0)) { prologue(A, lds); } SEAM(0);
    if (IN(1)) { norm_phase(A.in[0], A.in[1], XR, 1, A.in[10], MODV, MODV + 1024, H); } SEAM(1);
    if (IN(2)) { pg8::Gemm g{H, (const bf16*)(ws + WS_WEVIN), 1024, 1024, 1024}; pg8::StaticOrder S; S.init(T, 3072, G, bx);
        pg8::Epi8<EInProj0> E{{PROJ, (float*)(ws + WS_DT), A.out + O_K, A.out + O_V}}; pg8::gemm_phase(ldsl, g, S, E); } SEAM(2);
    if (IN(3)) {
        unsigned* ctr = (unsigned*)(ws + WS_CTL); volatile int* slot = (volatile int*)(lds + SLOT_OFF);
        for (;;) { __syncthreads(); if (opaque_tid() == 0) *slot = (int)atomicAdd(ctr, 1u); __syncthreads(); const int it = *slot; if (it >= 640) break; ssd_item(A, lds, it); }
        for (;;) { __syncthreads(); if (opaque_tid() == 0) *slot = (int)atomicAdd(ctr + 64, 1u); __syncthreads(); const int it = *slot; if (it >= 1536) break; attn_pair(A, lds, it); }
    } SEAM(3);
    if (IN(4)) { gate_phase((const bf16*)(ws + WS_R1), PROJ, A.in[22]); } SEAM(4);
    if (IN(5)) { pg8::Gemm g{PROJ, (const bf16*)(ws + WS_WEVOUT), 1024, PLD, 1024}; pg8::StaticOrder S; S.init(T, 1024, G, bx);
        pg8::Epi8<EResid> E{{A.in[0], A.in[1], XR, MODV + 2048, 1}}; pg8::gemm_phase(ldsl, g, S, E); } SEAM(5);
    if (IN(6)) { norm_phase(A.in[0], A.in[1], XR, 0, A.in[11], MODV + 3072, MODV + 4096, H); } SEAM(6);
    if (IN(7)) { pg8::Gemm g{H, (const bf16*)(ws + WS_WFUP), 1024, 1024, 1024}; pg8::StaticOrder S; S.init(T, 5632, G, bx);
        pg8::Epi8<ESwiglu> E{{Gb}}; pg8::gemm_phase(ldsl, g, S, E); } SEAM(7);
    if (IN(8)) { pg8::Gemm g{Gb, (const bf16*)(ws + WS_WFDN), 2816, 2816, 2816}; pg8::StaticOrder S; S.init(T, 1024, G, bx);
        pg8::Epi8<EResid> E{{A.in[0], A.in[1], XR, MODV + 5120, 0}}; pg8::gemm_phase(ldsl, g, S, E); } SEAM(8);
    const float* MODV1 = MODV + 9 * 6144;
    if (IN(9)) { norm_phase(A.in[0], A.in[1], XR, 0, A.in[10] + 1024, MODV1, MODV1 + 1024, H);
        __syncthreads();
        const int tid = opaque_tid(); float* scr = (float*)(lds + (tid >> 6) * 17408); const int gw = bx * 8 + (tid >> 6), NGW = G * 8, lane = tid & 63;
        transpose_all<2>(A.in[12] + (size_t)1024 * 2816, 1024, 2816, 2816, (bf16*)(ws + WS_WFUP), scr, gw, NGW, lane);
        transpose_all<3>(A.in[13] + (size_t)1024 * 2816, 1024, 2816, 2816, (bf16*)(ws + WS_WFUP), scr, gw, NGW, lane);
        transpose_all<0>(A.in[14] + (size_t)2816 * 1024, 2816, 1024, 1024, (bf16*)(ws + WS_WFDN), scr, gw, NGW, lane);
        __syncthreads(); } SEAM(9);
    if (IN(10)) { pg8::Gemm g{H, (const bf16*)(ws + WS_WODIN), 1024, 1024, 1024}; pg8::StaticOrder S; S.init(T, 1536, G, bx);
        pg8::Epi8<EInProj1> E{{A2, ZTL, ZTC}}; pg8::gemm_phase(ldsl, g, S, E); } SEAM(10);
    if (IN(11)) { pg8::Gemm g{A2, (const bf16*)(ws + WS_WBS), 256, 512, 256}; pg8::SchedS5 S{G, bx, 192};
        pg8::Epi8<ESloc> E{{(float*)(ws + WS_R1)}}; pg8::gemm_phase(ldsl, g, S, E); } SEAM(11);
    if (IN(12)) { s5_scan_phase(A); } SEAM(12);
    if (IN(13)) {
        { pg8::Gemm g{(const bf16*)(ws + WS_DFTL), ZTL, 4096, 4096, 4096}; pg8::StaticOrder S; S.init(2048, 4096, 128, bx < 128 ? bx : (1 << 30));
          pg8::Epi8<EFnetL> E{{MIX2}}; pg8::gemm_phase(ldsl, g, S, E); }
        { pg8::Gemm g{A2, (const bf16*)(ws + WS_WWY), 512, 512, 512}; pg8::SchedS5 S{128, bx >= 128 ? bx - 128 : (1 << 30), 192};
          pg8::Epi8<EY> E{{G5}}; pg8::gemm_phase(ldsl, g, S, E); }
        { pg8::Gemm g{(const bf16*)(ws + WS_DFTC), ZTC, 512, 512, 512}; pg8::StaticOrder S; S.init(256, 16384, 64, bx >= 192 ? bx - 192 : (1 << 30));
          pg8::Epi8<EFnetC> E{{MIX2}}; pg8::gemm_phase(ldsl, g, S, E); }
    } SEAM(13);
    if (IN(14)) { pg8::Gemm g{G5, (const bf16*)(ws + WS_WGLU), 512, 512, 512}; pg8::StaticOrder S; S.init(T, 512, G, bx);
        pg8::Epi8<EGlu> E{{G5, A.in[35], MIX2}}; pg8::gemm_phase(ldsl, g, S, E); } SEAM(14);
    if (IN(15)) { pg8::Gemm g{MIX2, (const bf16*)(ws + WS_WODOUT), 1024, 1024, 1024}; pg8::StaticOrder S; S.init(T, 1024, G, bx);
        pg8::Epi8<EResid> E{{A.in[0], A.in[1], XR, MODV1 + 2048, 0}}; pg8::gemm_phase(ldsl, g, S, E); } SEAM(15);
    if (IN(16)) { norm_phase(A.in[0], A.in[1], XR, 0, A.in[11] + 1024, MODV1 + 3072, MODV1 + 4096, H); } SEAM(16);
    if (IN(17)) { pg8::Gemm g{H, (const bf16*)(ws + WS_WFUP), 1024, 1024, 1024}; pg8::StaticOrder S; S.init(T, 5632, G, bx);
        pg8::Epi8<ESwiglu> E{{Gb}}; pg8::gemm_phase(ldsl, g, S, E); } SEAM(17);
    if (IN(18)) { pg8::Gemm g{Gb, (const bf16*)(ws + WS_WFDN), 2816, 2816, 2816}; pg8::StaticOrder S; S.init(T, 1024, G, bx);
        pg8::Epi8<EResid> E{{A.in[0], A.in[1], XR, MODV1 + 5120, 0}}; pg8::gemm_phase(ldsl, g, S, E); } SEAM(18);
    if (IN(19)) { final_norm_phase(XR, A.in[15]); }
#undef IN
#undef SEAM
}

extern "C" void kernel_launch(void* const* d_in, const int* in_sizes, int n_in, void* d_out, int out_size, void* d_ws, size_t ws_size, hipStream_t stream) {
    static int grid = 0;
    if (grid == 0) {
        if (n_in != 37 || ws_size < WS_END) { fprintf(stderr, "kernel_launch: unexpected n_in %d / ws %zu\n", n_in, ws_size); grid = -1; return; }
        int dev = 0, cus = 0, per_cu = 0;
        hipGetDevice(&dev); hipDeviceGetAttribute(&cus, hipDeviceAttributeMultiprocessorCount, dev);
        if (hipFuncSetAttribute((const void*)mk_fwd, hipFuncAttributeMaxDynamicSharedMemorySize, LDS_BYTES) != hipSuccess) { fprintf(stderr, "kernel_launch: hipFuncSetAttribute failed\n"); grid = -1; return; }
        hipOccupancyMaxActiveBlocksPerMultiprocessor(&per_cu, (const void*)mk_fwd, 512, LDS_BYTES);
        (void)hipGetLastError();
        if (per_cu < 1) per_cu = 1;
        grid = cus * 1;
        if (grid <= 0) grid = 256;
    }
    if (grid < 0) return;
    hipMemsetAsync((char*)d_ws + WS_CTL, 0, CTL_BYTES, stream);
    Args a{};
    for (int i = 0; i < 37; ++i) a.in[i] = (const float*)d_in[i];
    a.out = (float*)d_out; a.ws = (unsigned char*)d_ws;
#if MK_MODE == 1
    for (int ph = 0; ph < NPH; ++ph) { a.ph_lo = ph; a.ph_hi = ph + 1; hipLaunchKernelGGL(mk_fwd, dim3(grid), dim3(512), LDS_BYTES, stream, a); }
#else
    a.ph_lo = 0; a.ph_hi = NPH;
    void* params[] = {&a};
    hipError_t e = hipLaunchCooperativeKernel((const void*)mk_fwd, dim3(grid), dim3(512), params, LDS_BYTES, stream);
    if (e != hipSuccess) fprintf(stderr, "cooperative launch failed: %s (grid %d)\n", hipGetErrorString(e), grid);
#endif
}
```

Baseline: 2.262 ms.

## Fuse RMSNorm into GEMM epilogues via row sum-of-squares and precomputed shift terms

Removes the standalone norm phases. Each residual GEMM epilogue now accumulates per-row sums of squares with atomics and writes the unnormalised modulated activation. The following GEMM applies rstd together with a precomputed shift·W bias term in its own epilogue. It also splits the SSD depthwise conv into a separate phase and moves DFT and S5 weight generation into idle blocks of earlier phases. Args are read from the kernarg segment to cut register pressure. In exchange it adds atomics and workspace, and it changes rounding because the normalisation is applied after the bf16 GEMM.

```diff
diff --git a/kernel.hip b/kernel.hip
--- a/kernel.hip
+++ b/kernel.hip
@@ -22,8 +22,10 @@
 constexpr int LDS_BYTES = 147456;
 constexpr int SLOT_OFF = LDS_BYTES - 64;
 constexpr size_t MiB = 1u << 20;
-constexpr size_t WS_CTL = 0, CTL_BYTES = 524288, WS_BAR = 4096;
+constexpr size_t WS_CTL = 0, CTL_BYTES = 1048576, WS_BAR = 4096;
 constexpr size_t WS_MODV = 64 * 1024;
+constexpr size_t WS_RSS = 512 * 1024;
+constexpr size_t WS_SW = 249 * MiB;
 constexpr size_t WS_DT = 1 * MiB;
 constexpr size_t WS_WEVIN = 2 * MiB;
 constexpr size_t WS_WEVOUT = 8 * MiB;
@@ -36,13 +38,17 @@
 constexpr size_t WS_WBS = 33 * MiB;
 constexpr size_t WS_WWY = 37 * MiB;
 constexpr size_t WS_DFTL = 45 * MiB;
-constexpr size_t WS_R1 = 62 * MiB;
-constexpr size_t WS_R2 = 110 * MiB;
-constexpr size_t WS_END = 242 * MiB;
+constexpr size_t WS_XC = 33 * MiB;
+constexpr size_t WS_R1 = 69 * MiB;
+constexpr size_t WS_R2 = 117 * MiB;
+constexpr size_t WS_END = 250 * MiB;
+constexpr size_t SW0_OFF = 0, SW1_OFF = 9 * 3072, SW2_OFF = SW1_OFF + 9 * 5632, SW3_OFF = SW2_OFF + 9 * 1536;
 constexpr size_t R2_A2 = 0, R2_ZTL = 48 * MiB, R2_ZTC = 80 * MiB, R2_G5 = 96 * MiB;
 constexpr size_t O_K = 25165824, O_V = 29360128, O_SSD = 33554432, O_S5 = 35651584;
 
 struct Args { const float* in[37]; float* out; unsigned char* ws; int ph_lo, ph_hi; };
+typedef const __attribute__((address_space(4))) Args CArgs;
+__device__ __forceinline__ CArgs* kargs() { CArgs* p = (CArgs*)__builtin_amdgcn_kernarg_segment_ptr(); asm volatile("" : "+s"(p)); return p; }
 
 __device__ __forceinline__ unsigned f2bf(float f) { unsigned u = __builtin_bit_cast(unsigned, f); return (u + 0x7fffu + ((u >> 16) & 1u)) >> 16; }
 __device__ __forceinline__ unsigned pk2(float lo, float hi) { return f2bf(lo) | (f2bf(hi) << 16); }
@@ -95,6 +101,56 @@
             for (int m = 0; m < 4; ++m) { const int row = u.pm * BM + ai * HALF + wr * 64 + m * 16 + fr;
 #pragma unroll
                 for (int bj = 0; bj < 2; ++bj) { const int col0 = u.pn * BM + bj * HALF + wc * 32 + 8 * fq; f(row, col0, acc[ai][bj][m][0], acc[ai][bj][m][1]); } }
+    }
+};
+
+template <class F> struct Epi8N {
+    static constexpr bool PERM = true;
+    F f; const float* rss; const float* sw; int n;
+    __device__ __forceinline__ void operator()(const f32x4 (&acc)[2][2][4][2], const Unit& u, int wr, int wc, int fr, int fq) const {
+        const int row0 = u.pm * BM + wr * 64 + fr, colb = u.pn * BM + wc * 32 + 8 * fq;
+        const float* s = sw + mod_row(u.pm * BM) * n + colb;
+        float rs[2][4]; f32x4 sv[2][2];
+#pragma unroll
+        for (int ai = 0; ai < 2; ++ai)
+#pragma unroll
+            for (int m = 0; m < 4; ++m) rs[ai][m] = rss[row0 + ai * HALF + m * 16];
+#pragma unroll
+        for (int bj = 0; bj < 2; ++bj) { sv[bj][0] = *(const f32x4*)(s + bj * HALF); sv[bj][1] = *(const f32x4*)(s + bj * HALF + 4); }
+#pragma unroll
+        for (int ai = 0; ai < 2; ++ai)
+#pragma unroll
+            for (int m = 0; m < 4; ++m) { const float rstd = rsqrtf(rs[ai][m] * (1.f / 1024.f) + 1e-6f);
+#pragma unroll
+                for (int bj = 0; bj < 2; ++bj) f(row0 + ai * HALF + m * 16, colb + bj * HALF, acc[ai][bj][m][0] * rstd + sv[bj][0], acc[ai][bj][m][1] * rstd + sv[bj][1]); }
+    }
+};
+struct EpiResid {
+    static constexpr bool PERM = true;
+    const float* xp; const float* xs; float* XR; const float* gate; int first; bf16* Hn; const float* gam; const float* scale; float* rss;
+    __device__ __forceinline__ void operator()(const f32x4 (&acc)[2][2][4][2], const Unit& u, int wr, int wc, int fr, int fq) const {
+        const int row0 = u.pm * BM + wr * 64 + fr, colb = u.pn * BM + wc * 32 + 8 * fq, mr = mod_row(u.pm * BM);
+        f32x4 gv[2][2], qv[2][2];
+#pragma unroll
+        for (int bj = 0; bj < 2; ++bj)
+#pragma unroll
+            for (int h = 0; h < 2; ++h) { const int c = colb + bj * HALF + 4 * h; gv[bj][h] = *(const f32x4*)(gate + mr * 6144 + c);
+                qv[bj][h] = Hn ? *(const f32x4*)(gam + c) * (*(const f32x4*)(scale + mr * 6144 + c) + 1.f) : (f32x4){0.f, 0.f, 0.f, 0.f}; }
+#pragma unroll
+        for (int am = 0; am < 8; ++am) { const int ai = am >> 2, m = am & 3; const int row = row0 + ai * HALF + m * 16;
+            f32x4 bv[2][2];
+            { const float* b = first ? (row < TC ? xp + (size_t)row * D : xs + (size_t)(row - TC) * D) : XR + (size_t)row * D;
+#pragma unroll
+              for (int bj = 0; bj < 2; ++bj) { bv[bj][0] = *(const f32x4*)(b + colb + bj * HALF); bv[bj][1] = *(const f32x4*)(b + colb + bj * HALF + 4); } }
+            float ss = 0.f;
+#pragma unroll
+            for (int bj = 0; bj < 2; ++bj) { const f32x4 o0 = bv[bj][0] + gv[bj][0] * acc[ai][bj][m][0], o1 = bv[bj][1] + gv[bj][1] * acc[ai][bj][m][1];
+                float* o = XR + (size_t)row * D + colb + bj * HALF; *(f32x4*)o = o0; *(f32x4*)(o + 4) = o1;
+                ss += (o0[0] * o0[0] + o0[1] * o0[1]) + (o0[2] * o0[2] + o0[3] * o0[3]) + (o1[0] * o1[0] + o1[1] * o1[1]) + (o1[2] * o1[2] + o1[3] * o1[3]);
+                if (Hn) *(u32x4*)(Hn + (size_t)row * D + colb + bj * HALF) = pack8(o0 * qv[bj][0], o1 * qv[bj][1]); }
+            ss += __shfl_xor(ss, 16); ss += __shfl_xor(ss, 32);
+            if (fq == 0) atomicAdd(rss + row, ss);
+        }
     }
 };
 
@@ -195,13 +251,6 @@
             if (row < TC && col >= PK) { float* o = (col < PV) ? outk + (size_t)row * 512 + (col - PK) : outv + (size_t)row * 512 + (col - PV); *(f32x4*)o = v0; *(f32x4*)(o + 4) = v1; }
         } else if (col == 2816) { float* o = DT + (size_t)row * 8; *(f32x4*)o = v0; *(f32x4*)(o + 4) = v1; }
     } };
-struct EResid { const float* xp; const float* xs; float* XR; const float* gate; int first;
-    __device__ __forceinline__ void operator()(int row, int col, f32x4 v0, f32x4 v1) const {
-        const float* g = gate + mod_row(row) * 6144 + col;
-        const float* b = first ? (row < TC ? xp + (size_t)row * D : xs + (size_t)(row - TC) * D) + col : XR + (size_t)row * D + col;
-        const f32x4 g0 = *(const f32x4*)g, g1 = *(const f32x4*)(g + 4), b0 = *(const f32x4*)b, b1 = *(const f32x4*)(b + 4);
-        float* o = XR + (size_t)row * D + col; *(f32x4*)o = b0 + g0 * v0; *(f32x4*)(o + 4) = b1 + g1 * v1;
-    } };
 struct ESwiglu { bf16* G;
     __device__ __forceinline__ void operator()(int row, int col, f32x4 v0, f32x4 v1) const {
         u32x2 w; w.x = cvt_pk_bf16(silu_f(v0[0]) * v1[0], silu_f(v0[1]) * v1[1]); w.y = cvt_pk_bf16(silu_f(v0[2]) * v1[2], silu_f(v0[3]) * v1[3]);
@@ -309,7 +358,7 @@
     } else { float ar, ai; cpow(lre, lim, step, 1.f, ar, ai); ar -= 1.f; const float den = lre * lre + lim * lim; kr = (ar * lre + ai * lim) / den; ki = (ai * lre - ar * lim) / den; }
 }
 
-__device__ __forceinline__ void prologue(const Args& A, unsigned char* lds) {
+__device__ __forceinline__ void prologue(CArgs& A, unsigned char* lds) {
     const int tid = opaque_tid(), lane = tid & 63, wave = tid >> 6, G = gridDim.x;
     const int gw = blockIdx.x * 8 + wave, NGW = G * 8;
     const int gt = blockIdx.x * 512 + tid, NGT = G * 512;
@@ -352,23 +401,31 @@
     transpose_all<0>(A.in[14], 2816, 1024, 1024, (bf16*)(ws + WS_WFDN), scr, gw, NGW, lane);
     for (int it = gw; it < 512; it += NGW) fold_item(A.in[25], (bf16*)(ws + WS_WODIN), scr, it, lane);
     { u32x4* z = (u32x4*)(ws + WS_WEVIN + (size_t)2824 * 1024 * 2); const int n16 = 248 * 1024 * 2 / 16; for (int i = gt; i < n16; i += NGT) z[i] = (u32x4){0u, 0u, 0u, 0u}; }
-    { bf16* DL = (bf16*)(ws + WS_DFTL); const float sc = 0.02209708691207961f;
-      for (int i = gt; i < 2048 * 256; i += NGT) { const int k = i >> 8, l0 = (i & 255) * 8; float c[8], s[8];
+    { bf16* DC = (bf16*)(ws + WS_DFTC); const float sc2 = 0.0625f;
+      for (int i = gt; i < 256 * 32; i += NGT) { const int k = i >> 5, l0 = (i & 31) * 8; float c[8], s[8];
+#pragma unroll
+        for (int e = 0; e < 8; ++e) { const int m = (k * (l0 + e)) & 255; const float x = m * (1.f / 128.f); c[e] = cospif(x) * sc2; s[e] = -sinpif(x) * sc2; }
+        u32x4 a, b; a.x = pk2(c[0], c[1]); a.y = pk2(c[2], c[3]); a.z = pk2(c[4], c[5]); a.w = pk2(c[6], c[7]); b.x = pk2(s[0], s[1]); b.y = pk2(s[2], s[3]); b.z = pk2(s[4], s[5]); b.w = pk2(s[6], s[7]);
+        *(u32x4*)(DC + (size_t)k * 512 + l0) = a; *(u32x4*)(DC + (size_t)k * 512 + 256 + l0) = b; } }
+}
+
+__device__ __forceinline__ void gen_dftl(unsigned char* ws, int vb, int VG) {
+    const int gt = vb * 512 + opaque_tid(), NGT = VG * 512;
+    bf16* DL = (bf16*)(ws + WS_DFTL); const float sc = 0.02209708691207961f;
+    for (int i = gt; i < 2048 * 256; i += NGT) { const int k = i >> 8, l0 = (i & 255) * 8; float c[8], s[8];
 #pragma unroll
         for (int e = 0; e < 8; ++e) { const int m = (k * (l0 + e)) & 2047; const float x = m * (1.f / 1024.f); c[e] = cospif(x) * sc; s[e] = -sinpif(x) * sc; }
         u32x4 a, b; a.x = pk2(c[0], c[1]); a.y = pk2(c[2], c[3]); a.z = pk2(c[4], c[5]); a.w = pk2(c[6], c[7]); b.x = pk2(s[0], s[1]); b.y = pk2(s[2], s[3]); b.z = pk2(s[4], s[5]); b.w = pk2(s[6], s[7]);
         *(u32x4*)(DL + (size_t)k * 4096 + l0) = a; *(u32x4*)(DL + (size_t)k * 4096 + 2048 + l0) = b; }
-      bf16* DC = (bf16*)(ws + WS_DFTC); const float sc2 = 0.0625f;
-      for (int i = gt; i < 256 * 32; i += NGT) { const int k = i >> 5, l0 = (i & 31) * 8; float c[8], s[8];
-#pragma unroll
-        for (int e = 0; e < 8; ++e) { const int m = (k * (l0 + e)) & 255; const float x = m * (1.f / 128.f); c[e] = cospif(x) * sc2; s[e] = -sinpif(x) * sc2; }
-        u32x4 a, b; a.x = pk2(c[0], c[1]); a.y = pk2(c[2], c[3]); a.z = pk2(c[4], c[5]); a.w = pk2(c[6], c[7]); b.x = pk2(s[0], s[1]); b.y = pk2(s[2], s[3]); b.z = pk2(s[4], s[5]); b.w = pk2(s[6], s[7]);
-        *(u32x4*)(DC + (size_t)k * 512 + l0) = a; *(u32x4*)(DC + (size_t)k * 512 + 256 + l0) = b; } }
+}
+
+__device__ __forceinline__ void gen_s5(CArgs& A, unsigned char* lds, int vb, int VG) {
+    const int tid = opaque_tid(); const int gt = vb * 512 + tid, NGT = VG * 512; unsigned char* ws = A.ws;
     { const float* lamr = A.in[26]; const float* lami = A.in[27]; const float* lstep = A.in[28];
       const float* bre = A.in[29]; const float* bim = A.in[30]; const float* cre = A.in[31]; const float* cim = A.in[32]; const float* dsk = A.in[33];
       bf16* WY = (bf16*)(ws + WS_WWY); bf16* BS = (bf16*)(ws + WS_WBS);
       { float* Qr = (float*)lds; float* Qi = Qr + 2048; float* Tt = Qi + 2048;
-        for (int item = blockIdx.x; item < 512; item += G) {
+        for (int item = vb; item < 512; item += VG) {
           const int g = item >> 4, tau = item & 15;
           __syncthreads();
 #pragma unroll
@@ -411,29 +468,43 @@
     }
 }
 
-__device__ __forceinline__ void norm_phase(const float* xp, const float* xs, const float* XR, int first, const float* gam, const float* shift, const float* scale, bf16* H) {
+__device__ __forceinline__ void normpass0(const float* xp, const float* xs, const float* gam, const float* scale, bf16* H, float* rss) {
     const int tid_ = opaque_tid(); const int lane = tid_ & 63, gw = blockIdx.x * 8 + (tid_ >> 6), NGW = gridDim.x * 8;
     for (int row = gw; row < T; row += NGW) {
-        const float* xr = first ? (row < TC ? xp + (size_t)row * D : xs + (size_t)(row - TC) * D) : XR + (size_t)row * D;
+        const float* xr = row < TC ? xp + (size_t)row * D : xs + (size_t)(row - TC) * D;
         f32x4 v[4]; float s = 0.f;
 #pragma unroll
         for (int j = 0; j < 4; ++j) { v[j] = *(const f32x4*)(xr + 4 * lane + 256 * j); s += (v[j][0] * v[j][0] + v[j][1] * v[j][1]) + (v[j][2] * v[j][2] + v[j][3] * v[j][3]); }
-        const float rstd = rsqrtf(wave_sum(s) * (1.f / D) + 1e-6f);
+        s = wave_sum(s); if (lane == 0) rss[row] = s;
         const int mr = mod_row(row);
 #pragma unroll
-        for (int j = 0; j < 4; ++j) { const int c = 4 * lane + 256 * j; const f32x4 g = *(const f32x4*)(gam + c), sh = *(const f32x4*)(shift + mr * 6144 + c), sc = *(const f32x4*)(scale + mr * 6144 + c);
-            const f32x4 y = v[j] * rstd * g * (sc + 1.f) + sh; u32x2 w; w.x = cvt_pk_bf16(y[0], y[1]); w.y = cvt_pk_bf16(y[2], y[3]); *(u32x2*)(H + (size_t)row * D + c) = w; }
-    }
-}
-__device__ __forceinline__ void final_norm_phase(float* XR, const float* gam) {
+        for (int j = 0; j < 4; ++j) { const int c = 4 * lane + 256 * j; const f32x4 g = *(const f32x4*)(gam + c), sc = *(const f32x4*)(scale + mr * 6144 + c);
+            const f32x4 y = v[j] * g * (sc + 1.f); u32x2 w; w.x = cvt_pk_bf16(y[0], y[1]); w.y = cvt_pk_bf16(y[2], y[3]); *(u32x2*)(H + (size_t)row * D + c) = w; }
+    }
+}
+__device__ __forceinline__ void sw_compute(const bf16* WT, int N, const float* shift, float* SWo, float* sh, int gw0, int NGW0) {
+    const int tid = opaque_tid(), lane = tid & 63;
+    __syncthreads();
+    for (int i = tid; i < 9 * 1024; i += 512) sh[i] = shift[(i >> 10) * 6144 + (i & 1023)];
+    __syncthreads();
+    for (int n = gw0; n < N; n += NGW0) {
+        float w[16];
+#pragma unroll
+        for (int j = 0; j < 4; ++j) { const u32x2 a = *(const u32x2*)(WT + (size_t)n * 1024 + 4 * lane + 256 * j); w[4 * j] = bflo(a.x); w[4 * j + 1] = bfhi(a.x); w[4 * j + 2] = bflo(a.y); w[4 * j + 3] = bfhi(a.y); }
+#pragma unroll
+        for (int r = 0; r < 9; ++r) { float s = 0.f;
+#pragma unroll
+            for (int j = 0; j < 4; ++j) { const f32x4 q = *(const f32x4*)(sh + r * 1024 + 4 * lane + 256 * j); s += (w[4 * j] * q[0] + w[4 * j + 1] * q[1]) + (w[4 * j + 2] * q[2] + w[4 * j + 3] * q[3]); }
+            s = wave_sum(s); if (lane == 0) SWo[r * N + n] = s; }
+    }
+    __syncthreads();
+}
+__device__ __forceinline__ void final_norm_phase(float* XR, const float* gam, const float* rss) {
     const int tid_ = opaque_tid(); const int lane = tid_ & 63, gw = blockIdx.x * 8 + (tid_ >> 6), NGW = gridDim.x * 8;
     for (int row = gw; row < T; row += NGW) {
-        float* xr = XR + (size_t)row * D; f32x4 v[4]; float s = 0.f;
-#pragma unroll
-        for (int j = 0; j < 4; ++j) { v[j] = *(const f32x4*)(xr + 4 * lane + 256 * j); s += (v[j][0] * v[j][0] + v[j][1] * v[j][1]) + (v[j][2] * v[j][2] + v[j][3] * v[j][3]); }
-        const float rstd = rsqrtf(wave_sum(s) * (1.f / D) + 1e-6f);
-#pragma unroll
-        for (int j = 0; j < 4; ++j) { const int c = 4 * lane + 256 * j; const f32x4 g = *(const f32x4*)(gam + c); *(f32x4*)(xr + c) = v[j] * rstd * g; }
+        float* xr = XR + (size_t)row * D; const float rstd = rsqrtf(rss[row] * (1.f / D) + 1e-6f);
+#pragma unroll
+        for (int j = 0; j < 4; ++j) { const int c = 4 * lane + 256 * j; const f32x4 g = *(const f32x4*)(gam + c); *(f32x4*)(xr + c) = *(const f32x4*)(xr + c) * rstd * g; }
     }
 }
 __device__ __forceinline__ void gate_phase(const bf16* YD, bf16* PROJ, const float* gam) {
@@ -456,7 +527,33 @@
     }
 }
 
-__device__ __forceinline__ void ssd_item(const Args& A, unsigned char* lds, int item) {
+__device__ __forceinline__ void conv_phase(CArgs& A) {
+    const int gt = blockIdx.x * 512 + opaque_tid(), NGT = gridDim.x * 512;
+    const bf16* PROJ = (const bf16*)(A.ws + WS_R2); bf16* XC = (bf16*)(A.ws + WS_XC); const float* cw = A.in[17]; const float* cb = A.in[18];
+    for (int i = gt; i < (T / 4) * 96; i += NGT) {
+        const int tq = i / 96, cg8 = i - tq * 96, t0 = tq * 4, ch = cg8 * 8;
+        const int L = t0 < TC ? 256 : 2048, tl = t0 < TC ? (t0 & 255) : ((t0 - TC) & 2047);
+        u32x4 raw[8];
+#pragma unroll
+        for (int q = 0; q < 8; ++q) { const int dt = q - 2; const int tt = min(max(tl + dt, 0), L - 1); raw[q] = *(const u32x4*)(PROJ + (size_t)(t0 - tl + tt) * PLD + PX + ch); }
+        f32x4 w0[5], w1[5];
+#pragma unroll
+        for (int wv = 0; wv < 5; ++wv) { w0[wv] = *(const f32x4*)(cw + wv * 768 + ch); w1[wv] = *(const f32x4*)(cw + wv * 768 + ch + 4); }
+        const f32x4 b0 = *(const f32x4*)(cb + ch), b1 = *(const f32x4*)(cb + ch + 4);
+#pragma unroll
+        for (int o = 0; o < 4; ++o) { f32x4 a0 = b0, a1 = b1;
+#pragma unroll
+            for (int wv = 0; wv < 5; ++wv) { const int tt = tl + o + wv - 2; const float mk = (tt >= 0 && tt < L) ? 1.f : 0.f; const u32x4 rw = raw[o + wv];
+                const f32x4 x0 = {bflo(rw.x), bfhi(rw.x), bflo(rw.y), bfhi(rw.y)}, x1 = {bflo(rw.z), bfhi(rw.z), bflo(rw.w), bfhi(rw.w)};
+                a0 = a0 + w0[wv] * x0 * mk; a1 = a1 + w1[wv] * x1 * mk; }
+            f32x4 s0, s1;
+#pragma unroll
+            for (int e = 0; e < 4; ++e) { s0[e] = silu_f(a0[e]); s1[e] = silu_f(a1[e]); }
+            *(u32x4*)(XC + (size_t)(t0 + o) * 768 + ch) = pack8(s0, s1); }
+    }
+}
+
+__device__ __forceinline__ void ssd_item(CArgs& A, unsigned char* lds, int item) {
     const int tid = opaque_tid(), lane = tid & 63, w = __builtin_amdgcn_readfirstlane(tid >> 6), fr = lane & 15, fq = lane >> 4;
     int seq, dir, h, L, tok0, nch; bool lat;
     if (item < 128) { lat = true; seq = item >> 4; dir = (item >> 3) & 1; h = item & 7; L = 2048; tok0 = TC + seq * 2048; nch = 16; }
@@ -465,7 +562,6 @@
     bf16* Cm = (bf16*)lds; bf16* Bm = Cm + 128 * 72; bf16* XT = Bm + 128 * 72; bf16* BT = XT + 64 * 136; bf16* Mm = BT + 64 * 136; bf16* ST = Mm + 128 * 136;
     float* cum = (float*)(ST + 64 * 72); float* dtv = cum + 128; float* da = dtv + 128;
     const bf16* PROJ = (const bf16*)(A.ws + WS_R2); const float* DT = (const float*)(A.ws + WS_DT); bf16* YD = (bf16*)(A.ws + WS_R1);
-    const float* convw = A.in[17]; const float* convb = A.in[18];
     const int pt = w >> 1, nt0 = 2 * (w & 1);
     f32x4 st[2];
 #pragma unroll
@@ -473,13 +569,18 @@
 #pragma unroll
         for (int r = 0; r < 4; ++r) { const int p = 16 * pt + 4 * fq + r, n = 16 * (nt0 + q) + fr; st[q][r] = lat ? A.in[4][(size_t)((seq * 2 + dir) * 8 + h) * 4096 + p * 64 + n] : 0.f; }
     const float Aneg = -__expf(A.in[19][dir * 8 + h]); const float dtb = A.in[20][dir * 8 + h]; const float Dh = A.in[21][h];
-    float* cwl = da + 128;
-    for (int i = tid; i < 6 * 192; i += 512) { const int wv = i / 192, cc = i - wv * 192; const int ch = cc < 64 ? h * 64 + cc : (cc < 128 ? 512 + g * 64 + (cc - 64) : 640 + g * 64 + (cc - 128));
-        cwl[i] = wv < 5 ? convw[wv * 768 + ch] : convb[ch]; }
+    const bf16* XC = (const bf16*)(A.ws + WS_XC);
+    u32x4 raw[6]; float dtr = 0.f;
+#define SSD_FETCH(C_) do { int tl_ = tid; asm volatile("" : "+v"(tl_)); \
+        _Pragma("unroll") for (int it = 0; it < 6; ++it) { const int idx = tl_ + 512 * it; const int j = idx & 127, cgp = idx >> 7; const int t = dir ? (L - 1 - ((C_) * 128 + j)) : ((C_) * 128 + j); \
+            const int ch = cgp < 8 ? h * 64 + cgp * 8 : (cgp < 16 ? 512 + g * 64 + (cgp - 8) * 8 : 640 + g * 64 + (cgp - 16) * 8); \
+            raw[it] = *(const u32x4*)(XC + (size_t)(tok0 + t) * 768 + ch); } \
+        if (tl_ < 128) { const int t = dir ? (L - 1 - ((C_) * 128 + tl_)) : ((C_) * 128 + tl_); dtr = DT[(size_t)(tok0 + t) * 8 + h]; } } while (0)
+    SSD_FETCH(0);
     for (int c = 0; c < nch; ++c) {
         int tl = tid; asm volatile("" : "+v"(tl));
         float dav = 0.f;
-        if (tid < 128) { const int j = tid; const int t = dir ? (L - 1 - (c * 128 + j)) : (c * 128 + j); const float x = DT[(size_t)(tok0 + t) * 8 + h] + dtb; const float dt = x > 20.f ? x : log1pf(__expf(x)); dtv[j] = dt; dav = dt * Aneg;
+        if (tid < 128) { const float x = dtr + dtb; const float dt = x > 20.f ? x : log1pf(__expf(x)); dtv[tid] = dt; dav = dt * Aneg;
 #pragma unroll
             for (int o = 1; o < 64; o <<= 1) { const float tv = __shfl_up(dav, o); if (lane >= o) dav += tv; }
             if (tid == 63) da[0] = dav; }
@@ -487,40 +588,24 @@
         for (int q = 0; q < 2; ++q)
 #pragma unroll
             for (int r = 0; r < 4; ++r) ST[(16 * pt + 4 * fq + r) * 72 + 16 * (nt0 + q) + fr] = (bf16)f2bf(st[q][r]);
-        u32x4 raw[2][5];
-#define SSD_ISSUE(B0) do { _Pragma("unroll") for (int it = 0; it < 2; ++it) { const int idx = tl + 512 * (it + (B0)); const int j = idx / 24, cgp = idx - j * 24; const int t = dir ? (L - 1 - (c * 128 + j)) : (c * 128 + j); \
-            const int ch = cgp < 8 ? h * 64 + cgp * 8 : (cgp < 16 ? 512 + g * 64 + (cgp - 8) * 8 : 640 + g * 64 + (cgp - 16) * 8); \
-            _Pragma("unroll") for (int wv = 0; wv < 5; ++wv) { const int tt = min(max(t + wv - 2, 0), L - 1); raw[it][wv] = *(const u32x4*)(PROJ + (size_t)(tok0 + tt) * PLD + PX + ch); } } } while (0)
-        SSD_ISSUE(0);
         __syncthreads();
         if (tid < 128) { if (tid >= 64) dav += da[0]; cum[tid] = dav; }
         __syncthreads();
         const float cl = cum[127];
-        for (int bt = 0; bt < 3; ++bt) {
-#pragma unroll
-        for (int it = 0; it < 2; ++it) { const int idx = tl + 512 * (it + 2 * bt); const int j = idx / 24, cgp = idx - j * 24; const int t = dir ? (L - 1 - (c * 128 + j)) : (c * 128 + j);
-            const int cc0 = cgp * 8;
-            float acc[8];
-            { const f32x4 b0 = *(const f32x4*)(cwl + 5 * 192 + cc0), b1 = *(const f32x4*)(cwl + 5 * 192 + cc0 + 4); acc[0] = b0[0]; acc[1] = b0[1]; acc[2] = b0[2]; acc[3] = b0[3]; acc[4] = b1[0]; acc[5] = b1[1]; acc[6] = b1[2]; acc[7] = b1[3]; }
-#pragma unroll
-            for (int wv = 0; wv < 5; ++wv) { const int tt = t + wv - 2; const float mk = (tt >= 0 && tt < L) ? 1.f : 0.f; const u32x4 rw = raw[it][wv];
-                const f32x4 w0 = *(const f32x4*)(cwl + wv * 192 + cc0) * mk, w1 = *(const f32x4*)(cwl + wv * 192 + cc0 + 4) * mk;
-                acc[0] += w0[0] * bflo(rw.x); acc[1] += w0[1] * bfhi(rw.x); acc[2] += w0[2] * bflo(rw.y); acc[3] += w0[3] * bfhi(rw.y);
-                acc[4] += w1[0] * bflo(rw.z); acc[5] += w1[1] * bfhi(rw.z); acc[6] += w1[2] * bflo(rw.w); acc[7] += w1[3] * bfhi(rw.w); }
-#pragma unroll
-            for (int e = 0; e < 8; ++e) acc[e] = silu_f(acc[e]);
+#pragma unroll
+        for (int it = 0; it < 6; ++it) { const int idx = tl + 512 * it; const int j = idx & 127, cgp = idx >> 7; const u32x4 rw = raw[it];
             if (cgp < 8) { const float dt = dtv[j];
-#pragma unroll
-                for (int e = 0; e < 8; ++e) XT[(cgp * 8 + e) * 136 + j] = (bf16)f2bf(acc[e] * dt); }
+                const float v[8] = {bflo(rw.x) * dt, bfhi(rw.x) * dt, bflo(rw.y) * dt, bfhi(rw.y) * dt, bflo(rw.z) * dt, bfhi(rw.z) * dt, bflo(rw.w) * dt, bfhi(rw.w) * dt};
+#pragma unroll
+                for (int e = 0; e < 8; ++e) XT[(cgp * 8 + e) * 136 + j] = (bf16)f2bf(v[e]); }
             else if (cgp < 16) { const float te = __expf(cl - cum[j]); const int n0 = (cgp - 8) * 8;
-                u32x4 o; o.x = pk2(acc[0], acc[1]); o.y = pk2(acc[2], acc[3]); o.z = pk2(acc[4], acc[5]); o.w = pk2(acc[6], acc[7]); *(u32x4*)(Bm + j * 72 + n0) = o;
-#pragma unroll
-                for (int e = 0; e < 8; ++e) BT[(n0 + e) * 136 + j] = (bf16)f2bf(acc[e] * te); }
-            else { const int n0 = (cgp - 16) * 8; u32x4 o; o.x = pk2(acc[0], acc[1]); o.y = pk2(acc[2], acc[3]); o.z = pk2(acc[4], acc[5]); o.w = pk2(acc[6], acc[7]); *(u32x4*)(Cm + j * 72 + n0) = o; }
-        }
-        if (bt < 2) SSD_ISSUE(2 * bt + 2);
-        }
-#undef SSD_ISSUE
+                *(u32x4*)(Bm + j * 72 + n0) = rw;
+                const float v[8] = {bflo(rw.x) * te, bfhi(rw.x) * te, bflo(rw.y) * te, bfhi(rw.y) * te, bflo(rw.z) * te, bfhi(rw.z) * te, bflo(rw.w) * te, bfhi(rw.w) * te};
+#pragma unroll
+                for (int e = 0; e < 8; ++e) BT[(n0 + e) * 136 + j] = (bf16)f2bf(v[e]); }
+            else { *(u32x4*)(Cm + j * 72 + (cgp - 16) * 8) = rw; }
+        }
+        if (c + 1 < nch) SSD_FETCH(c + 1);
         __syncthreads();
         {
             const bf16x8 af0 = ldfrag(Cm + 16 * w * 72, 72, lane, 0), af1 = ldfrag(Cm + 16 * w * 72, 72, lane, 1);
@@ -559,6 +644,7 @@
         }
         __syncthreads();
     }
+#undef SSD_FETCH
     if (!lat) {
 #pragma unroll
         for (int q = 0; q < 2; ++q)
@@ -570,7 +656,7 @@
 template <int CTRL> __device__ __forceinline__ float dpp_f(float v) { return __builtin_bit_cast(float, __builtin_amdgcn_update_dpp(0, __builtin_bit_cast(int, v), CTRL, 0xF, 0xF, true)); }
 __device__ __forceinline__ float red16_max(float v) { v = fmaxf(v, dpp_f<0xB1>(v)); v = fmaxf(v, dpp_f<0x4E>(v)); v = fmaxf(v, dpp_f<0x141>(v)); v = fmaxf(v, dpp_f<0x140>(v)); return v; }
 __device__ __forceinline__ float red16_sum(float v) { v += dpp_f<0xB1>(v); v += dpp_f<0x4E>(v); v += dpp_f<0x141>(v); v += dpp_f<0x140>(v); return v; }
-__device__ __forceinline__ void attn_pair(const Args& A, unsigned char* lds, int pairidx) {
+__device__ __forceinline__ void attn_pair(CArgs& A, unsigned char* lds, int pairidx) {
     const int tid = opaque_tid(), half = __builtin_amdgcn_readfirstlane(tid >> 8), ht = tid & 255, lane = tid & 63, w = __builtin_amdgcn_readfirstlane((tid >> 6) & 3), fr = lane & 15, fq = lane >> 4;
     unsigned char* hl = lds + half * 49152;
     bf16* Ksb = (bf16*)hl; bf16* Vtb = Ksb + 2 * 64 * 72; bf16* Ps = Vtb + 2 * 64 * 72 + w * 16 * 72; float* rp = (float*)(hl + 46080);
@@ -586,8 +672,14 @@
     f32x4 o[4]; float m[4], l[4];
 #pragma unroll
     for (int q = 0; q < 4; ++q) { o[q] = (f32x4){0.f, 0.f, 0.f, 0.f}; m[q] = -1e30f; l[q] = 0.f; }
+    int bio[4][4];
+#pragma unroll
+    for (int t = 0; t < 4; ++t)
+#pragma unroll
+        for (int rr = 0; rr < 4; ++rr) { const int qc = 16 * w + 4 * fq + rr, kc = 16 * t + fr; const int cs = min(max(qc - 8, 0), 48); bio[t][rr] = ((kc >= cs) && (kc < cs + 16)) ? (kc - qc + 15) : -1; }
+    const int tlo = max(w - 1, 0), thi = min(w + 1, 3);
     f32x4 pf[2][4];
-#define ATT_PREFETCH(TI) do { _Pragma("unroll") for (int u_ = 0; u_ < 2; ++u_) { const int idx_ = ht + 256 * u_; const int key_ = idx_ >> 3, dc_ = idx_ & 7; \
+#define ATT_PREFETCH(TI) do { _Pragma("unroll") for (int u_ = 0; u_ < 2; ++u_) { const int idx_ = ht + 256 * u_; const int key_ = idx_ & 63, dc_ = idx_ >> 6; \
         if (lat && (TI) >= 8) { const size_t off_ = (((size_t)b * 256 + ((TI) - 8) * 64 + key_) * 8 + h) * 64 + dc_ * 8; \
             pf[u_][0] = *(const f32x4*)(A.in[2] + off_); pf[u_][1] = *(const f32x4*)(A.in[2] + off_ + 4); pf[u_][2] = *(const f32x4*)(A.in[3] + off_); pf[u_][3] = *(const f32x4*)(A.in[3] + off_ + 4); } \
         else { const size_t tok_ = lat ? (size_t)(TC + b * 2048 + (rs + (TI)) * 64 + key_) : (size_t)(b * 256 + (TI) * 64 + key_); \
@@ -596,7 +688,7 @@
     for (int ti = 0; ti < ntiles; ++ti) {
         bf16* Ks = Ksb + (ti & 1) * 64 * 72; bf16* Vt = Vtb + (ti & 1) * 64 * 72;
 #pragma unroll
-        for (int u = 0; u < 2; ++u) { const int idx = ht + 256 * u; const int key = idx >> 3, dc = idx & 7; u32x4 kv, vv;
+        for (int u = 0; u < 2; ++u) { const int idx = ht + 256 * u; const int key = idx & 63, dc = idx >> 6; u32x4 kv, vv;
             if (lat && ti >= 8) { kv.x = pk2(pf[u][0][0], pf[u][0][1]); kv.y = pk2(pf[u][0][2], pf[u][0][3]); kv.z = pk2(pf[u][1][0], pf[u][1][1]); kv.w = pk2(pf[u][1][2], pf[u][1][3]);
                 vv.x = pk2(pf[u][2][0], pf[u][2][1]); vv.y = pk2(pf[u][2][2], pf[u][2][3]); vv.z = pk2(pf[u][3][0], pf[u][3][1]); vv.w = pk2(pf[u][3][2], pf[u][3][3]); }
             else { kv = __builtin_bit_cast(u32x4, pf[u][0]); vv = __builtin_bit_cast(u32x4, pf[u][1]); }
@@ -606,23 +698,23 @@
             vt[288] = (bf16)(vv.z & 0xffff); vt[360] = (bf16)(vv.z >> 16); vt[432] = (bf16)(vv.w & 0xffff); vt[504] = (bf16)(vv.w >> 16); }
         if (ti + 1 < ntiles) ATT_PREFETCH(ti + 1);
         __syncthreads();
+        const bool loc = lat && ti < 8;
         f32x4 s[4];
 #pragma unroll
-        for (int t = 0; t < 4; ++t) { s[t] = (f32x4){0.f, 0.f, 0.f, 0.f};
-#pragma unroll
-            for (int ks = 0; ks < 2; ++ks) s[t] = mma16(qf[ks], ldfrag(Ks + 16 * t * 72, 72, lane, ks), s[t]); }
-        if (lat && ti < 8) { const int dr = rs + ti - r + 7;
-#pragma unroll
-            for (int t = 0; t < 4; ++t)
-#pragma unroll
-                for (int rr = 0; rr < 4; ++rr) { const int qc = 16 * w + 4 * fq + rr, kc = 16 * t + fr; const int cs = min(max(qc - 8, 0), 48); const bool ok = (kc >= cs) && (kc < cs + 16);
-                    const int bi = min(max(kc - qc + 15, 0), 30); s[t][rr] = ok ? s[t][rr] + rp[dr * 31 + bi] : -1e30f; } }
+        for (int t = 0; t < 4; ++t) {
+            if (!loc || (t >= tlo && t <= thi)) { s[t] = (f32x4){0.f, 0.f, 0.f, 0.f};
+#pragma unroll
+                for (int ks = 0; ks < 2; ++ks) s[t] = mma16(qf[ks], ldfrag(Ks + 16 * t * 72, 72, lane, ks), s[t]);
+                if (loc) { const float* rpr = rp + (rs + ti - r + 7) * 31;
+#pragma unroll
+                    for (int rr = 0; rr < 4; ++rr) s[t][rr] = bio[t][rr] >= 0 ? s[t][rr] + rpr[bio[t][rr]] : -1e30f; } }
+            else s[t] = (f32x4){-1e30f, -1e30f, -1e30f, -1e30f}; }
 #pragma unroll
         for (int rr = 0; rr < 4; ++rr) {
             float mx = red16_max(fmaxf(fmaxf(s[0][rr], s[1][rr]), fmaxf(s[2][rr], s[3][rr])));
             const float mn = fmaxf(m[rr], mx); const float al = __expf(m[rr] - mn); m[rr] = mn; float sum = 0.f;
 #pragma unroll
-            for (int t = 0; t < 4; ++t) { const float p = __expf(s[t][rr] - mn); s[t][rr] = p; sum += p; }
+            for (int t = 0; t < 4; ++t) { const float p = (!loc || (t >= tlo && t <= thi)) ? __expf(s[t][rr] - mn) : 0.f; s[t][rr] = p; sum += p; }
             sum = red16_sum(sum);
             l[rr] = l[rr] * al + sum;
 #pragma unroll
@@ -634,9 +726,9 @@
             for (int rr = 0; rr < 4; ++rr) Ps[(4 * fq + rr) * 72 + 16 * t + fr] = (bf16)f2bf(s[t][rr]);
         LDS_WAIT(); asm volatile("" ::: "memory");
 #pragma unroll
-        for (int ks = 0; ks < 2; ++ks) { const bf16x8 pa = ldfrag(Ps, 72, lane, ks);
-#pragma unroll
-            for (int q = 0; q < 4; ++q) o[q] = mma16(pa, ldfrag(Vt + 16 * q * 72, 72, lane, ks), o[q]); }
+        for (int ks = 0; ks < 2; ++ks) { if (!loc || (2 * ks + 1 >= tlo && 2 * ks <= thi)) { const bf16x8 pa = ldfrag(Ps, 72, lane, ks);
+#pragma unroll
+            for (int q = 0; q < 4; ++q) o[q] = mma16(pa, ldfrag(Vt + 16 * q * 72, 72, lane, ks), o[q]); } }
     }
 #undef ATT_PREFETCH
 #pragma unroll
@@ -645,7 +737,7 @@
         for (int q = 0; q < 4; ++q) op[16 * q] = (bf16)f2bf(o[q][rr] * inv); }
 }
 
-__device__ __forceinline__ void s5_scan_phase(const Args& A) {
+__device__ __forceinline__ void s5_scan_phase(CArgs& A) {
     const int gt = blockIdx.x * 512 + opaque_tid(), NGT = gridDim.x * 512;
     const float* Sloc = (const float*)(A.ws + WS_R1); bf16* A2 = (bf16*)(A.ws + WS_R2 + R2_A2);
     for (int idx = gt; idx < 163840; idx += NGT) {
@@ -730,56 +822,70 @@
     __syncthreads();
 }
 
-__global__ void __launch_bounds__(512, 2) mk_fwd(Args A) {
+__global__ void __launch_bounds__(512, 2) mk_fwd(Args Aparam) {
     extern __shared__ __attribute__((aligned(16))) unsigned char lds[];
     cg::grid_group grid = cg::this_grid();
     const int G = gridDim.x, bx = blockIdx.x;
-    unsigned char* ws = A.ws;
+    unsigned char* ws = Aparam.ws;
     LAS unsigned char* ldsl = (LAS unsigned char*)lds;
-    const int lo = A.ph_lo, hi = A.ph_hi;
+    const int lo = Aparam.ph_lo, hi = Aparam.ph_hi;
 #define IN(k) (lo <= (k) && (k) < hi)
-#define SEAM(k) do { if (IN(k) && IN((k) + 1)) { if ((k) == 0) grid.sync(); else xcd_barrier(xb); } } while (0)
+#define SEAM(k) do { if (IN(k) && (k) + 1 < hi) { if (hi > 1000) grid.sync(); else xcd_barrier(xb); } } while (0)
     volatile unsigned* xst = (volatile unsigned*)(lds + SLOT_OFF + 16);
     if (threadIdx.x == 0) { xst[0] = 0u; xst[1] = 0u; }
     __syncthreads();
     XcdBarrier xb; xb.bar = (unsigned*)(ws + WS_BAR); xb.x = 0; xb.st = xst;
     if (hi - lo > 1) xb = xcd_barrier_post((unsigned*)(ws + WS_BAR), xst);
-    float* XR = A.out;
-    const float* MODV = (const float*)(ws + WS_MODV);
-    bf16* H = (bf16*)(ws + WS_R1); bf16* PROJ = (bf16*)(ws + WS_R2); bf16* Gb = (bf16*)(ws + WS_R2);
-    bf16* MIX2 = (bf16*)(ws + WS_R1); bf16* A2 = (bf16*)(ws + WS_R2 + R2_A2); bf16* ZTL = (bf16*)(ws + WS_R2 + R2_ZTL); bf16* ZTC = (bf16*)(ws + WS_R2 + R2_ZTC); bf16* G5 = (bf16*)(ws + WS_R2 + R2_G5);
-
-    if (IN(0)) { prologue(A, lds); } SEAM(0);
-    if (IN(1)) { norm_phase(A.in[0], A.in[1], XR, 1, A.in[10], MODV, MODV + 1024, H); } SEAM(1);
-    if (IN(2)) { pg8::Gemm g{H, (const bf16*)(ws + WS_WEVIN), 1024, 1024, 1024}; pg8::StaticOrder S; S.init(T, 3072, G, bx);
-        pg8::Epi8<EInProj0> E{{PROJ, (float*)(ws + WS_DT), A.out + O_K, A.out + O_V}}; pg8::gemm_phase(ldsl, g, S, E); } SEAM(2);
-    if (IN(3)) {
+#define XR (A.out)
+#define MODV ((const float*)(ws + WS_MODV))
+#define MODV1 (MODV + 9 * 6144)
+#define H ((bf16*)(ws + WS_R1))
+#define PROJ ((bf16*)(ws + WS_R2))
+#define Gb ((bf16*)(ws + WS_R2))
+#define MIX2 ((bf16*)(ws + WS_R1))
+#define A2 ((bf16*)(ws + WS_R2 + R2_A2))
+#define ZTL ((bf16*)(ws + WS_R2 + R2_ZTL))
+#define ZTC ((bf16*)(ws + WS_R2 + R2_ZTC))
+#define G5 ((bf16*)(ws + WS_R2 + R2_G5))
+#define RSS ((float*)(ws + WS_RSS))
+#define SWT ((float*)(ws + WS_SW))
+#define H2 ((bf16*)(ws + WS_R2 + 84 * MiB))
+#define G1 ((bf16*)(ws + WS_R1))
+    if (IN(0)) { CArgs& A = *kargs(); unsigned char* ws = A.ws; (void)ws; prologue(A, lds); } SEAM(0);
+    if (IN(1)) { CArgs& A = *kargs(); unsigned char* ws = A.ws; (void)ws; normpass0(A.in[0], A.in[1], A.in[10], MODV + 1024, H, RSS);
+        const int tid = opaque_tid(); const int gw = bx * 8 + (tid >> 6), NGW = G * 8;
+        sw_compute((const bf16*)(ws + WS_WEVIN), 3072, MODV, SWT + SW0_OFF, (float*)lds, gw, NGW);
+        sw_compute((const bf16*)(ws + WS_WFUP), 5632, MODV + 3072, SWT + SW1_OFF, (float*)lds, gw, NGW);
+        sw_compute((const bf16*)(ws + WS_WODIN), 1536, MODV1, SWT + SW2_OFF, (float*)lds, gw, NGW); } SEAM(1);
+    if (IN(2)) { CArgs& A = *kargs(); unsigned char* ws = A.ws; (void)ws; pg8::Gemm g{H, (const bf16*)(ws + WS_WEVIN), 1024, 1024, 1024}; pg8::StaticOrder S; S.init(T, 3072, G, bx);
+        pg8::Epi8N<EInProj0> E{{PROJ, (float*)(ws + WS_DT), A.out + O_K, A.out + O_V}, RSS, SWT + SW0_OFF, 3072}; pg8::gemm_phase(ldsl, g, S, E); } SEAM(2);
+    if (IN(2)) { CArgs& A = *kargs(); conv_phase(A); } SEAM(2);
+    if (IN(3)) { CArgs& A = *kargs(); unsigned char* ws = A.ws; (void)ws;
         unsigned* ctr = (unsigned*)(ws + WS_CTL); volatile int* slot = (volatile int*)(lds + SLOT_OFF);
         for (;;) { __syncthreads(); if (opaque_tid() == 0) *slot = (int)atomicAdd(ctr, 1u); __syncthreads(); const int it = *slot; if (it >= 640) break; ssd_item(A, lds, it); }
         for (;;) { __syncthreads(); if (opaque_tid() == 0) *slot = (int)atomicAdd(ctr + 64, 1u); __syncthreads(); const int it = *slot; if (it >= 1536) break; attn_pair(A, lds, it); }
     } SEAM(3);
-    if (IN(4)) { gate_phase((const bf16*)(ws + WS_R1), PROJ, A.in[22]); } SEAM(4);
-    if (IN(5)) { pg8::Gemm g{PROJ, (const bf16*)(ws + WS_WEVOUT), 1024, PLD, 1024}; pg8::StaticOrder S; S.init(T, 1024, G, bx);
-        pg8::Epi8<EResid> E{{A.in[0], A.in[1], XR, MODV + 2048, 1}}; pg8::gemm_phase(ldsl, g, S, E); } SEAM(5);
-    if (IN(6)) { norm_phase(A.in[0], A.in[1], XR, 0, A.in[11], MODV + 3072, MODV + 4096, H); } SEAM(6);
-    if (IN(7)) { pg8::Gemm g{H, (const bf16*)(ws + WS_WFUP), 1024, 1024, 1024}; pg8::StaticOrder S; S.init(T, 5632, G, bx);
-        pg8::Epi8<ESwiglu> E{{Gb}}; pg8::gemm_phase(ldsl, g, S, E); } SEAM(7);
-    if (IN(8)) { pg8::Gemm g{Gb, (const bf16*)(ws + WS_WFDN), 2816, 2816, 2816}; pg8::StaticOrder S; S.init(T, 1024, G, bx);
-        pg8::Epi8<EResid> E{{A.in[0], A.in[1], XR, MODV + 5120, 0}}; pg8::gemm_phase(ldsl, g, S, E); } SEAM(8);
-    const float* MODV1 = MODV + 9 * 6144;
-    if (IN(9)) { norm_phase(A.in[0], A.in[1], XR, 0, A.in[10] + 1024, MODV1, MODV1 + 1024, H);
+    if (IN(4)) { CArgs& A = *kargs(); unsigned char* ws = A.ws; (void)ws; gate_phase((const bf16*)(ws + WS_R1), PROJ, A.in[22]); } SEAM(4);
+    if (IN(5)) { CArgs& A = *kargs(); unsigned char* ws = A.ws; (void)ws; pg8::Gemm g{PROJ, (const bf16*)(ws + WS_WEVOUT), 1024, PLD, 1024}; pg8::StaticOrder S; S.init(T, 1024, G, bx);
+        pg8::EpiResid E{A.in[0], A.in[1], XR, MODV + 2048, 1, H, A.in[11], MODV + 4096, RSS + T}; pg8::gemm_phase(ldsl, g, S, E);
+        if (bx >= 128) gen_dftl(ws, bx - 128, G - 128); } SEAM(5);
+    if (IN(7)) { CArgs& A = *kargs(); unsigned char* ws = A.ws; (void)ws; pg8::Gemm g{H, (const bf16*)(ws + WS_WFUP), 1024, 1024, 1024}; pg8::StaticOrder S; S.init(T, 5632, G, bx);
+        pg8::Epi8N<ESwiglu> E{{Gb}, RSS + T, SWT + SW1_OFF, 5632}; pg8::gemm_phase(ldsl, g, S, E); } SEAM(7);
+    if (IN(8)) { CArgs& A = *kargs(); unsigned char* ws = A.ws; (void)ws; pg8::Gemm g{Gb, (const bf16*)(ws + WS_WFDN), 2816, 2816, 2816}; pg8::StaticOrder S; S.init(T, 1024, G, bx);
+        pg8::EpiResid E{A.in[0], A.in[1], XR, MODV + 5120, 0, H, A.in[10] + 1024, MODV1 + 1024, RSS + 2 * T}; pg8::gemm_phase(ldsl, g, S, E);
+        if (bx >= 128) gen_s5(A, lds, bx - 128, G - 128); } SEAM(8);
+    if (IN(10)) { CArgs& A = *kargs(); unsigned char* ws = A.ws; (void)ws; pg8::Gemm g{H, (const bf16*)(ws + WS_WODIN), 1024, 1024, 1024}; pg8::StaticOrder S; S.init(T, 1536, G, bx);
+        pg8::Epi8N<EInProj1> E{{A2, ZTL, ZTC}, RSS + 2 * T, SWT + SW2_OFF, 1536}; pg8::gemm_phase(ldsl, g, S, E); } SEAM(10);
+    if (IN(11)) { CArgs& A = *kargs(); unsigned char* ws = A.ws; (void)ws; pg8::Gemm g{A2, (const bf16*)(ws + WS_WBS), 256, 512, 256}; pg8::SchedS5 S{G, bx, 192};
+        pg8::Epi8<ESloc> E{{(float*)(ws + WS_R1)}}; pg8::gemm_phase(ldsl, g, S, E); } SEAM(11);
+    if (IN(12)) { CArgs& A = *kargs(); unsigned char* ws = A.ws; (void)ws; s5_scan_phase(A);
         __syncthreads();
         const int tid = opaque_tid(); float* scr = (float*)(lds + (tid >> 6) * 17408); const int gw = bx * 8 + (tid >> 6), NGW = G * 8, lane = tid & 63;
         transpose_all<2>(A.in[12] + (size_t)1024 * 2816, 1024, 2816, 2816, (bf16*)(ws + WS_WFUP), scr, gw, NGW, lane);
         transpose_all<3>(A.in[13] + (size_t)1024 * 2816, 1024, 2816, 2816, (bf16*)(ws + WS_WFUP), scr, gw, NGW, lane);
         transpose_all<0>(A.in[14] + (size_t)2816 * 1024, 2816, 1024, 1024, (bf16*)(ws + WS_WFDN), scr, gw, NGW, lane);
-        __syncthreads(); } SEAM(9);
-    if (IN(10)) { pg8::Gemm g{H, (const bf16*)(ws + WS_WODIN), 1024, 1024, 1024}; pg8::StaticOrder S; S.init(T, 1536, G, bx);
-        pg8::Epi8<EInProj1> E{{A2, ZTL, ZTC}}; pg8::gemm_phase(ldsl, g, S, E); } SEAM(10);
-    if (IN(11)) { pg8::Gemm g{A2, (const bf16*)(ws + WS_WBS), 256, 512, 256}; pg8::SchedS5 S{G, bx, 192};
-        pg8::Epi8<ESloc> E{{(float*)(ws + WS_R1)}}; pg8::gemm_phase(ldsl, g, S, E); } SEAM(11);
-    if (IN(12)) { s5_scan_phase(A); } SEAM(12);
-    if (IN(13)) {
+        __syncthreads(); } SEAM(12);
+    if (IN(13)) { CArgs& A = *kargs(); unsigned char* ws = A.ws; (void)ws;
         { pg8::Gemm g{(const bf16*)(ws + WS_DFTL), ZTL, 4096, 4096, 4096}; pg8::StaticOrder S; S.init(2048, 4096, 128, bx < 128 ? bx : (1 << 30));
           pg8::Epi8<EFnetL> E{{MIX2}}; pg8::gemm_phase(ldsl, g, S, E); }
         { pg8::Gemm g{A2, (const bf16*)(ws + WS_WWY), 512, 512, 512}; pg8::SchedS5 S{128, bx >= 128 ? bx - 128 : (1 << 30), 192};
@@ -787,18 +893,33 @@
         { pg8::Gemm g{(const bf16*)(ws + WS_DFTC), ZTC, 512, 512, 512}; pg8::StaticOrder S; S.init(256, 16384, 64, bx >= 192 ? bx - 192 : (1 << 30));
           pg8::Epi8<EFnetC> E{{MIX2}}; pg8::gemm_phase(ldsl, g, S, E); }
     } SEAM(13);
-    if (IN(14)) { pg8::Gemm g{G5, (const bf16*)(ws + WS_WGLU), 512, 512, 512}; pg8::StaticOrder S; S.init(T, 512, G, bx);
-        pg8::Epi8<EGlu> E{{G5, A.in[35], MIX2}}; pg8::gemm_phase(ldsl, g, S, E); } SEAM(14);
-    if (IN(15)) { pg8::Gemm g{MIX2, (const bf16*)(ws + WS_WODOUT), 1024, 1024, 1024}; pg8::StaticOrder S; S.init(T, 1024, G, bx);
-        pg8::Epi8<EResid> E{{A.in[0], A.in[1], XR, MODV1 + 2048, 0}}; pg8::gemm_phase(ldsl, g, S, E); } SEAM(15);
-    if (IN(16)) { norm_phase(A.in[0], A.in[1], XR, 0, A.in[11] + 1024, MODV1 + 3072, MODV1 + 4096, H); } SEAM(16);
-    if (IN(17)) { pg8::Gemm g{H, (const bf16*)(ws + WS_WFUP), 1024, 1024, 1024}; pg8::StaticOrder S; S.init(T, 5632, G, bx);
-        pg8::Epi8<ESwiglu> E{{Gb}}; pg8::gemm_phase(ldsl, g, S, E); } SEAM(17);
-    if (IN(18)) { pg8::Gemm g{Gb, (const bf16*)(ws + WS_WFDN), 2816, 2816, 2816}; pg8::StaticOrder S; S.init(T, 1024, G, bx);
-        pg8::Epi8<EResid> E{{A.in[0], A.in[1], XR, MODV1 + 5120, 0}}; pg8::gemm_phase(ldsl, g, S, E); } SEAM(18);
-    if (IN(19)) { final_norm_phase(XR, A.in[15]); }
+    if (IN(14)) { CArgs& A = *kargs(); unsigned char* ws = A.ws; (void)ws; { pg8::Gemm g{G5, (const bf16*)(ws + WS_WGLU), 512, 512, 512}; pg8::StaticOrder S; S.init(T, 512, G, bx);
+        pg8::Epi8<EGlu> E{{G5, A.in[35], MIX2}}; pg8::gemm_phase(ldsl, g, S, E); }
+        if (bx >= 192) { const int tid = opaque_tid(); sw_compute((const bf16*)(ws + WS_WFUP), 5632, MODV1 + 3072, SWT + SW3_OFF, (float*)lds, (bx - 192) * 8 + (tid >> 6), (G - 192) * 8); } } SEAM(14);
+    if (IN(15)) { CArgs& A = *kargs(); unsigned char* ws = A.ws; (void)ws; pg8::Gemm g{MIX2, (const bf16*)(ws + WS_WODOUT), 1024, 1024, 1024}; pg8::StaticOrder S; S.init(T, 1024, G, bx);
+        pg8::EpiResid E{A.in[0], A.in[1], XR, MODV1 + 2048, 0, H2, A.in[11] + 1024, MODV1 + 4096, RSS + 3 * T}; pg8::gemm_phase(ldsl, g, S, E); } SEAM(15);
+    if (IN(17)) { CArgs& A = *kargs(); unsigned char* ws = A.ws; (void)ws; pg8::Gemm g{H2, (const bf16*)(ws + WS_WFUP), 1024, 1024, 1024}; pg8::StaticOrder S; S.init(T, 5632, G, bx);
+        pg8::Epi8N<ESwiglu> E{{G1}, RSS + 3 * T, SWT + SW3_OFF, 5632}; pg8::gemm_phase(ldsl, g, S, E); } SEAM(17);
+    if (IN(18)) { CArgs& A = *kargs(); unsigned char* ws = A.ws; (void)ws; pg8::Gemm g{G1, (const bf16*)(ws + WS_WFDN), 2816, 2816, 2816}; pg8::StaticOrder S; S.init(T, 1024, G, bx);
+        pg8::EpiResid E{A.in[0], A.in[1], XR, MODV1 + 5120, 0, (bf16*)nullptr, A.in[15], MODV1, RSS + 4 * T}; pg8::gemm_phase(ldsl, g, S, E); } SEAM(18);
+    if (IN(19)) { CArgs& A = *kargs(); unsigned char* ws = A.ws; (void)ws; final_norm_phase(XR, A.in[15], RSS + 4 * T); }
 #undef IN
 #undef SEAM
+#undef XR
+#undef MODV
+#undef MODV1
+#undef H
+#undef PROJ
+#undef Gb
+#undef MIX2
+#undef A2
+#undef ZTL
+#undef ZTC
+#undef G5
+#undef RSS
+#undef SWT
+#undef H2
+#undef G1
 }
 
 extern "C" void kernel_launch(void* const* d_in, const int* in_sizes, int n_in, void* d_out, int out_size, void* d_ws, size_t ws_size, hipStream_t stream) {
```

New measurement: 2.110 ms. -6.7%, faster.
